# Kernel optimization log

Hardware: AMD Instinct MI355X
Metric: run time of the kernel (lower is better)

Reference implementation:

```python
"""Hybrid decoder residual block (1 layer): parallel short-gated-convolution and HGRN2 branches merged
by per-channel sigmoid gates (Griffin-style), a dense SwiGLU FFN, pre-RMSNorm, adaLN conditioning, final RMSNorm.

Inputs:  x (BATCH, SEQ, D_MODEL) float32, c (BATCH, D_MODEL) float32, plus per-layer parameters.
Output:  (BATCH, SEQ, D_MODEL).
"""
import jax, jax.numpy as jnp
from jax import lax
import numpy as np

D_MODEL = 2048
BATCH = 4
SEQ = 4096
DEPTH = 1

CONV_WIDTH = 3
D_CONV = D_MODEL // 2
HGRN_HEADS = 8
HGRN_DK = 128
HGRN_DV = (D_MODEL // 2) // HGRN_HEADS
D_HGRN_K = HGRN_HEADS * HGRN_DK
D_HGRN_V = HGRN_HEADS * HGRN_DV
CHUNK = 64
D_FF = ((8 * D_MODEL // 3 + 255) // 256) * 256
N_MOD = 6
EPS = 1e-6
SPLITS = (D_CONV, D_CONV, D_CONV, D_HGRN_K, D_HGRN_K, D_HGRN_V, D_HGRN_V, D_MODEL, D_MODEL)
D_IN = sum(SPLITS)


def rmsnorm(x, g):
    xf = x.astype(jnp.float32)
    y = xf * lax.rsqrt(jnp.mean(xf * xf, axis=-1, keepdims=True) + EPS)
    return (y * g.astype(jnp.float32)).astype(x.dtype)


def causal_depthwise_conv(u, w):
    s = u.shape[1]
    upad = jnp.pad(u, ((0, 0), (CONV_WIDTH - 1, 0), (0, 0)))
    y = w[0] * upad[:, 0:s]
    for k in range(1, CONV_WIDTH):
        y = y + w[k] * upad[:, k:k + s]
    return y


def to_chunks(t):
    b, s, h, d = t.shape
    return t.reshape(b, s // CHUNK, CHUNK, h, d).transpose(1, 0, 3, 2, 4)


def from_chunks(t):
    n, b, h, c, d = t.shape
    return t.transpose(1, 0, 3, 2, 4).reshape(b, n * c, h, d)


def hgrn2_chunked(q, k, v, log_f):
    """S_t = diag(f_t) S_{t-1} + k_t^T v_t,  o_t = q_t S_t  (per head), chunkwise.
    q, k, log_f: (B, S, H, DK) float32; v: (B, S, H, DV) float32. Returns (B, S, H, DV)."""
    qc, kc, vc = to_chunks(q), to_chunks(k), to_chunks(v)
    bc = jnp.cumsum(to_chunks(log_f), axis=3)
    causal = jnp.tril(jnp.ones((CHUNK, CHUNK), dtype=bool))[:, :, None]
    b_, h_ = q.shape[0], q.shape[2]
    s0 = jnp.zeros((b_, h_, HGRN_DK, HGRN_DV), jnp.float32)

    def step(state, xs):
        qi, ki, vi, bi = xs
        b_last = bi[:, :, -1:, :]
        o_inter = jnp.einsum('bhtk,bhkv->bhtv', qi * jnp.exp(bi), state)
        diff = bi[:, :, :, None, :] - bi[:, :, None, :, :]
        decay = jnp.exp(jnp.where(causal, diff, -jnp.inf))
        scores = jnp.einsum('bhtk,bhtsk,bhsk->bhts', qi, decay, ki)
        o_intra = jnp.einsum('bhts,bhsv->bhtv', scores, vi)
        new_state = (jnp.swapaxes(jnp.exp(b_last), -1, -2) * state
                     + jnp.einsum('bhsk,bhsv->bhkv', ki * jnp.exp(b_last - bi), vi))
        return new_state, o_inter + o_intra

    _, o = lax.scan(step, s0, (qc, kc, vc, bc))
    return from_chunks(o)


def setup_inputs(seed: int = 0) -> dict:
    key = jax.random.key(seed)
    ks = jax.random.split(key, 20)

    def nrm(k, shape, fan_in):
        return jax.random.normal(k, shape, jnp.float32) * (fan_in ** -0.5)

    def gain(k, shape):
        return 1.0 + 0.02 * jax.random.normal(k, shape, jnp.float32)

    return {
        "x": jax.random.normal(ks[0], (BATCH, SEQ, D_MODEL), jnp.float32),
        "c": jax.random.normal(ks[1], (BATCH, D_MODEL), jnp.float32),
        "w_ada": nrm(ks[2], (DEPTH, D_MODEL, N_MOD * D_MODEL), D_MODEL) * 0.5,
        "b_ada": 0.02 * jax.random.normal(ks[3], (DEPTH, N_MOD * D_MODEL), jnp.float32),
        "norm_mix_g": gain(ks[4], (DEPTH, D_MODEL)),
        "w_in": nrm(ks[5], (DEPTH, D_MODEL, D_IN), D_MODEL),
        "conv_w": nrm(ks[6], (DEPTH, CONV_WIDTH, D_CONV), CONV_WIDTH),
        "lb_param": jax.random.normal(ks[7], (DEPTH + 1, D_HGRN_K), jnp.float32),
        "gnorm_g": gain(ks[8], (DEPTH, HGRN_DV)),
        "w_conv_out": nrm(ks[9], (DEPTH, D_CONV, D_MODEL), D_CONV),
        "w_hgrn_out": nrm(ks[10], (DEPTH, D_HGRN_V, D_MODEL), D_HGRN_V),
        "w_o": nrm(ks[11], (DEPTH, D_MODEL, D_MODEL), D_MODEL),
        "norm_ffn_g": gain(ks[12], (DEPTH, D_MODEL)),
        "w_ffn_gate": nrm(ks[13], (DEPTH, D_MODEL, D_FF), D_MODEL),
        "w_ffn_up": nrm(ks[14], (DEPTH, D_MODEL, D_FF), D_MODEL),
        "w_ffn_down": nrm(ks[15], (DEPTH, D_FF, D_MODEL), D_FF),
        "norm_final_g": gain(ks[16], (D_MODEL,)),
    }


def reference(x, c, w_ada, b_ada, norm_mix_g, w_in, conv_w, lb_param, gnorm_g,
              w_conv_out, w_hgrn_out, w_o, norm_ffn_g, w_ffn_gate, w_ffn_up, w_ffn_down,
              norm_final_g):
    b, s, _ = x.shape
    lb_all = jnp.cumsum(jax.nn.softmax(lb_param.astype(jnp.float32), axis=0), axis=0)
    split_idx = list(np.cumsum(SPLITS)[:-1])
    c_act = jax.nn.silu(c)

    for l in range(DEPTH):
        mod = c_act @ w_ada[l] + b_ada[l]
        sh_m, sc_m, gt_m, sh_f, sc_f, gt_f = [m[:, None, :] for m in jnp.split(mod, N_MOD, axis=-1)]

        h = rmsnorm(x, norm_mix_g[l]) * (1.0 + sc_m) + sh_m
        proj = h @ w_in[l]
        a_b, a_c, a_x, q, f_logit, i_in, g_out, gate_a, gate_b = jnp.split(proj, split_idx, axis=-1)

        y_a = (a_b * causal_depthwise_conv(a_c * a_x, conv_w[l])) @ w_conv_out[l]

        lb = lb_all[l]
        f = lb + (1.0 - lb) * jax.nn.sigmoid(f_logit.astype(jnp.float32))
        qh = jax.nn.silu(q.astype(jnp.float32)).reshape(b, s, HGRN_HEADS, HGRN_DK)
        kh = (1.0 - f).reshape(b, s, HGRN_HEADS, HGRN_DK)
        log_f = jnp.log(f).reshape(b, s, HGRN_HEADS, HGRN_DK)
        vh = i_in.astype(jnp.float32).reshape(b, s, HGRN_HEADS, HGRN_DV)
        o = hgrn2_chunked(qh, kh, vh, log_f)
        o = rmsnorm(o, gnorm_g[l]) * jax.nn.silu(g_out.astype(jnp.float32)).reshape(b, s, HGRN_HEADS, HGRN_DV)
        y_b = o.reshape(b, s, D_HGRN_V).astype(x.dtype) @ w_hgrn_out[l]

        merged = jax.nn.sigmoid(gate_a) * y_a + jax.nn.sigmoid(gate_b) * y_b
        x = x + gt_m * (merged @ w_o[l])

        h2 = rmsnorm(x, norm_ffn_g[l]) * (1.0 + sc_f) + sh_f
        ff = (jax.nn.silu(h2 @ w_ffn_gate[l]) * (h2 @ w_ffn_up[l])) @ w_ffn_down[l]
        x = x + gt_f * ff

    return rmsnorm(x, norm_final_g)
```

## Files before the change

### kernel.hip

```cpp
#include <hip/hip_runtime.h>
#include <hip/hip_cooperative_groups.h>
#include <cstdio>
#include <cstdint>
namespace cg = cooperative_groups;

#ifndef MK_N_LAUNCHES
#define MK_N_LAUNCHES 1
#endif

#ifndef PROBE_DUP
#define PROBE_DUP -1
#endif

#define LAS __attribute__((address_space(3)))
typedef unsigned short bf16_t;
typedef short bf16x8 __attribute__((ext_vector_type(8)));
typedef float f32x4 __attribute__((ext_vector_type(4)));
typedef float f32x2 __attribute__((ext_vector_type(2)));
typedef unsigned u32x4 __attribute__((ext_vector_type(4)));
typedef unsigned u32x2 __attribute__((ext_vector_type(2)));
typedef unsigned short u16x4 __attribute__((ext_vector_type(4)));
typedef int i32x8 __attribute__((ext_vector_type(8)));
typedef int i32x4_ __attribute__((ext_vector_type(4)));

constexpr int D = 2048, BATCH = 4, SEQ = 4096, M = BATCH * SEQ;
constexpr int DC = 1024, HK = 1024, HV = 1024, NH = 8, CHUNK = 64, NCHUNK = SEQ / CHUNK;
constexpr int D_IN = 11264, D_FF = 5632, NMOD = 6 * D;
constexpr float EPS = 1e-6f;

constexpr size_t MiB = 1u << 20;
constexpr size_t WS_CTL = 0;
constexpr size_t CTL_MOD = 65536, CTL_RSS1 = 262144, CTL_RSS2 = 327680, CTL_ZERO_BYTES = 393216;
constexpr size_t CTL_LB = 393216, CTL_BIASGU = 397312;
constexpr int CW_BAR = 4096, CW_PANEL = 8192, CW_HEAD = 12288, CW_MODDONE = 14336, CW_XCCTAB = 14400;
constexpr size_t WS_WT_IN = 2 * MiB, WS_WT_GU = 46 * MiB, WS_WT_D = 90 * MiB, WS_WT_M = 112 * MiB, WS_WT_O = 120 * MiB;
constexpr size_t WS_H = 128 * MiB;
constexpr size_t WS_AB = 192 * MiB, WS_U = 224 * MiB, WS_Q = 256 * MiB, WS_V = 288 * MiB, WS_G = 320 * MiB, WS_LOGF = 352 * MiB, WS_ZO = 416 * MiB;
constexpr size_t WS_ACT = 192 * MiB;
constexpr size_t WS_X1 = 368 * MiB;
constexpr size_t WS_WT8 = 496 * MiB;
constexpr size_t WS_H8 = 416 * MiB;
constexpr size_t WS_END = 512 * MiB;

__device__ __forceinline__ float bf2f(unsigned h) { return __uint_as_float(h << 16); }
__device__ __forceinline__ unsigned cvt_pk_bf16(float lo, float hi) { unsigned r; asm volatile("v_cvt_pk_bf16_f32 %0, %1, %2" : "=v"(r) : "v"(lo), "v"(hi)); return r; }
__device__ __forceinline__ unsigned pack4_fp8(float a, float b, float c, float d) {
    a = __builtin_amdgcn_fmed3f(a, -448.f, 448.f); b = __builtin_amdgcn_fmed3f(b, -448.f, 448.f); c = __builtin_amdgcn_fmed3f(c, -448.f, 448.f); d = __builtin_amdgcn_fmed3f(d, -448.f, 448.f);
    int p = 0; p = __builtin_amdgcn_cvt_pk_fp8_f32(a, b, p, false); p = __builtin_amdgcn_cvt_pk_fp8_f32(c, d, p, true); return (unsigned)p; }
__device__ __forceinline__ float fast_rcp(float x) { return __builtin_amdgcn_rcpf(x); }
__device__ __forceinline__ float fast_exp(float x) { return __builtin_amdgcn_exp2f(x * 1.44269504089f); }
__device__ __forceinline__ float fast_log(float x) { return __builtin_amdgcn_logf(x) * 0.69314718056f; }
__device__ __forceinline__ float sigmoidf_(float x) { return fast_rcp(1.0f + fast_exp(-x)); }
__device__ __forceinline__ float siluf_(float x) { return x * sigmoidf_(x); }
__device__ __forceinline__ float wave_sum(float v) {
#pragma unroll
    for (int o = 1; o < 64; o <<= 1) v += __shfl_xor(v, o);
    return v;
}

namespace pg8 {
constexpr int BM = 256, BK = 64, HALF = 128, HTB = HALF * BK * 2, STAGE_BYTES = 8 * HTB, NXCD = 8, WGM = 8;
__host__ __device__ __forceinline__ int lds_byte(int r, int c) { return r * 128 + ((((c >> 3) ^ (r >> 1)) & 7) << 4) + (c & 7) * 2; }
__host__ __device__ __forceinline__ void stage_rc(int b, int& R, int& C) { R = b >> 7; C = ((((b >> 4) & 7) ^ (R >> 1)) & 7) * 8; }
__host__ __device__ __forceinline__ int perm32(int rho) { const int n = rho >> 4, i = rho & 15; return 8 * (i >> 2) + 4 * n + (i & 3); }

struct Unit { int pm, pn; };
struct Gemm { const bf16_t* A; const bf16_t* Bt; int M, N, K; };

struct StaticOrder {
    int nM, nN, nwg, G, c;
    __host__ __device__ void init(int M_, int N_, int G_, int c_) { nM = M_ / BM; nN = N_ / BM; nwg = nM * nN; G = G_; c = c_; }
    __host__ __device__ bool next(int i, Unit& u) const {
        const long L = (long)i * G + c; if (L >= nwg) return false;
        if (nN == 16 && nM == 64 && G == 256) {
            const int x = c & 7, j = c >> 3; u.pm = 8 * x + 4 * (i & 1) + (j & 3); u.pn = 8 * (i >> 1) + (j >> 2); return true; }
        if (nN == 28 && nM == 64 && G == 256) {
            const int x = c & 7, j = c >> 3;
            if (i < 6) { u.pm = 8 * x + 4 * (i & 1) + (j & 3); u.pn = 8 * (i >> 1) + (j >> 2); } else { u.pm = 8 * x + (j & 7); u.pn = 24 + (j >> 3); }
            return true; }
        if (nN == 44 && nM == 64 && G == 256) {
            const int x = c & 7, j = c >> 3;
            if (i < 10) { u.pm = 8 * x + 4 * (i & 1) + (j & 3); u.pn = 8 * (i >> 1) + (j >> 2); } else { u.pm = 8 * x + (j & 7); u.pn = 40 + (j >> 3); }
            return true; }
        if (nN == 8 && nM == 64 && G == 256) {
            const int x = c & 7, j = c >> 3; u.pm = 8 * x + 4 * i + (j & 3); u.pn = j >> 2; return true; }
        int wgid = (int)L; { const int q = nwg / NXCD, r = nwg % NXCD, xcd = wgid % NXCD, off = wgid / NXCD; wgid = (xcd < r ? xcd * (q + 1) : r * (q + 1) + (xcd - r) * q) + off; }
        const int nig = WGM * nN, gid = wgid / nig, fm = gid * WGM, gsz = (nM - fm) < WGM ? (nM - fm) : WGM;
        u.pm = fm + ((wgid % nig) % gsz); u.pn = (wgid % nig) / gsz; return true;
    }
};

template <class Epi, bool ALIGN_EPI, bool SP2, bool FP8 = false>
__device__ __forceinline__ void gemm_phase(LAS unsigned char* lds, const Gemm g, const StaticOrder& S, const Epi& E) {
    int tid_ = threadIdx.x; asm volatile("" : "+v"(tid_));
    const int tid = tid_, wid = __builtin_amdgcn_readfirstlane(tid >> 6), lane = tid & 63, wr = wid >> 2, wc = wid & 3, fr = lane & 15, fq = lane >> 4;
    const int K = g.K, nt = K / BK;
    unsigned voffA, voffB;
    { int R, C; stage_rc(tid * 16, R, C); const int Rb = (R & ~31) + perm32(R & 31);
        voffA = (unsigned)(R * K + C) * 2u; voffB = (unsigned)(Rb * K + C) * 2u; }
    const size_t qstep = (size_t)64 * K * 2;
    const size_t kstep = (size_t)(BK * 2);
    const size_t hstep = (size_t)HALF * K * 2;
    const size_t tstep = 2 * hstep;
    const unsigned ldsw = (unsigned)wid * 1024u;
    const int aoffk[2] = {lds_byte(wr * 64 + fr, fq * 8), lds_byte(wr * 64 + fr, 32 + fq * 8)}, boffk[2] = {lds_byte(wc * 32 + fr, fq * 8), lds_byte(wc * 32 + fr, 32 + fq * 8)};
#define PG8_SA(b, h) (((b) * 2 + (h)) * HTB)
#define PG8_SB(b, h) ((4 + (b) * 2 + (h)) * HTB)
#define PG8_STAGE(bufoff, gbase, voff) do { _Pragma("unroll") for (int _i = 0; _i < 2; ++_i) \
        __builtin_amdgcn_global_load_lds((const unsigned*)((const char*)(gbase) + _i * qstep + (voff)), (LAS unsigned*)(lds + (bufoff) + ldsw + _i * 8192), 16, 0, 0); } while (0)
#define PG8_LDA(dst, b, h) do { if constexpr (FP8) { _Pragma("unroll") for (int m = 0; m < 4; ++m) dst##8[m] = __builtin_shufflevector(*(const LAS i32x4_*)(lds + PG8_SA(b, h) + aoffk[0] + m * 2048), *(const LAS i32x4_*)(lds + PG8_SA(b, h) + aoffk[1] + m * 2048), 0, 1, 2, 3, 4, 5, 6, 7); } \
        else { _Pragma("unroll") for (int m = 0; m < 4; ++m) _Pragma("unroll") for (int k = 0; k < 2; ++k) dst[m][k] = *(const LAS bf16x8*)(lds + PG8_SA(b, h) + aoffk[k] + m * 2048); } } while (0)
#define PG8_LDB(dst, b, h) do { if constexpr (FP8) { _Pragma("unroll") for (int n = 0; n < 2; ++n) dst##8[n] = __builtin_shufflevector(*(const LAS i32x4_*)(lds + PG8_SB(b, h) + boffk[0] + n * 2048), *(const LAS i32x4_*)(lds + PG8_SB(b, h) + boffk[1] + n * 2048), 0, 1, 2, 3, 4, 5, 6, 7); } \
        else { _Pragma("unroll") for (int n = 0; n < 2; ++n) _Pragma("unroll") for (int k = 0; k < 2; ++k) dst[n][k] = *(const LAS bf16x8*)(lds + PG8_SB(b, h) + boffk[k] + n * 2048); } } while (0)
#define PG8_MMA(ai, bj, At, Bt) do { __builtin_amdgcn_s_setprio(1); \
        if constexpr (FP8) { _Pragma("unroll") for (int m = 0; m < 4; ++m) _Pragma("unroll") for (int n = 0; n < 2; ++n) \
            asm volatile("v_mfma_scale_f32_16x16x128_f8f6f4 %0, %1, %2, %0, %3, %3 op_sel_hi:[0,0,0]" : "+v"(acc[ai][bj][m][n]) : "v"(Bt##8[n]), "v"(At##8[m]), "v"(one_scale)); } \
        else { _Pragma("unroll") for (int m = 0; m < 4; ++m) _Pragma("unroll") for (int n = 0; n < 2; ++n) _Pragma("unroll") for (int k = 0; k < 2; ++k) \
            acc[ai][bj][m][n] = __builtin_amdgcn_mfma_f32_16x16x32_bf16(Bt[n][k], At[m][k], acc[ai][bj][m][n], 0, 0, 0); } \
        __builtin_amdgcn_s_setprio(0); } while (0)
#define PG8_WAIT_V(n) asm volatile("s_waitcnt vmcnt(" #n ")" ::: "memory")
#define PG8_WAIT_L(n) asm volatile("s_waitcnt lgkmcnt(" #n ")" ::: "memory")
#define PG8_BAR __builtin_amdgcn_s_barrier()
#define PG8_SCHED __builtin_amdgcn_sched_barrier(0)
    Unit cur, nxt; int ui = 0;
    if (!S.next(0, cur)) return;
    f32x4 acc[2][2][4][2];
#pragma unroll
    for (int a = 0; a < 2; ++a)
#pragma unroll
        for (int b = 0; b < 2; ++b)
#pragma unroll
            for (int m = 0; m < 4; ++m)
#pragma unroll
                for (int n = 0; n < 2; ++n) acc[a][b][m][n] = (f32x4){0.f, 0.f, 0.f, 0.f};
    const int one_scale = 0x7f7f7f7f;
    bf16x8 At[4][2], B0[2][2], B1[2][2]; i32x8 At8[4], B08[2], B18[2];
    const char* cA = (const char*)g.A + (size_t)cur.pm * tstep; const char* cB = (const char*)g.Bt + (size_t)cur.pn * tstep;
    if constexpr (SP2) {
        PG8_STAGE(PG8_SB(0, 0), cB, voffB); PG8_STAGE(PG8_SB(0, 1), cB + hstep, voffB); PG8_STAGE(PG8_SA(0, 0), cA, voffA); PG8_STAGE(PG8_SA(0, 1), cA + hstep, voffA);
        if (wr == 1) PG8_BAR;
        PG8_WAIT_V(2); PG8_BAR;
        PG8_STAGE(PG8_SB(1, 0), cB + kstep, voffB); PG8_STAGE(PG8_SA(1, 0), cA + kstep, voffA); PG8_STAGE(PG8_SB(1, 1), cB + hstep + kstep, voffB);
        PG8_WAIT_V(6); PG8_BAR;
    } else {
        PG8_STAGE(PG8_SB(0, 0), cB, voffB); PG8_STAGE(PG8_SA(0, 0), cA, voffA); PG8_STAGE(PG8_SB(0, 1), cB + hstep, voffB); PG8_STAGE(PG8_SA(0, 1), cA + hstep, voffA);
        if (wr == 1) PG8_BAR;
        PG8_WAIT_V(4); PG8_BAR;
        PG8_STAGE(PG8_SB(1, 0), cB + kstep, voffB); PG8_STAGE(PG8_SA(1, 0), cA + kstep, voffA); PG8_STAGE(PG8_SB(1, 1), cB + hstep + kstep, voffB);
        PG8_WAIT_V(6); PG8_BAR;
    }
    for (;;) {
        const bool has_next = S.next(ui + 1, nxt);
        const char* nA = has_next ? (const char*)g.A + (size_t)nxt.pm * tstep : cA; const char* nB = has_next ? (const char*)g.Bt + (size_t)nxt.pn * tstep : cB;
        for (int t = 0; t < nt; t += 2) {
            const bool last = (t == nt - 2);
            const char* a1 = cA + (size_t)(t + 1) * kstep;
            const char* a2 = last ? nA : cA + (size_t)(t + 2) * kstep; const char* b2 = last ? nB : cB + (size_t)(t + 2) * kstep;
            const char* a3 = a2 + kstep; const char* b3 = b2 + kstep;
            if constexpr (Epi::MIDK) { if (t == nt / 2) { int tl = threadIdx.x; asm volatile("" : "+v"(tl)); const int le = tl & 63; E.mid(acc, cur, wr, wc, le & 15, le >> 4); } }
            if constexpr (SP2) {
            PG8_LDB(B0, 0, 0); PG8_LDB(B1, 0, 1); PG8_SCHED; PG8_LDA(At, 0, 0); PG8_STAGE(PG8_SA(1, 1), a1 + hstep, voffA);
            PG8_WAIT_V(8); PG8_WAIT_L(0); PG8_BAR; PG8_MMA(0, 0, At, B0); PG8_MMA(0, 1, At, B1); PG8_BAR; PG8_SCHED;
            PG8_LDA(At, 0, 1); PG8_STAGE(PG8_SB(0, 0), b2, voffB); PG8_STAGE(PG8_SB(0, 1), b2 + hstep, voffB); PG8_STAGE(PG8_SA(0, 0), a2, voffA);
            PG8_WAIT_V(8); PG8_WAIT_L(0); PG8_BAR; PG8_MMA(1, 0, At, B0); PG8_MMA(1, 1, At, B1); PG8_BAR; PG8_SCHED;
            PG8_LDB(B0, 1, 0); PG8_LDB(B1, 1, 1); PG8_SCHED; PG8_LDA(At, 1, 0); PG8_STAGE(PG8_SA(0, 1), a2 + hstep, voffA);
            PG8_WAIT_V(8); PG8_WAIT_L(0); PG8_BAR; PG8_MMA(0, 0, At, B0); PG8_MMA(0, 1, At, B1); PG8_BAR; PG8_SCHED;
            PG8_LDA(At, 1, 1); PG8_STAGE(PG8_SB(1, 0), b3, voffB); PG8_STAGE(PG8_SB(1, 1), b3 + hstep, voffB); PG8_STAGE(PG8_SA(1, 0), a3, voffA);
            PG8_WAIT_V(8); PG8_WAIT_L(0); PG8_BAR; PG8_MMA(1, 0, At, B0); PG8_MMA(1, 1, At, B1); PG8_BAR; PG8_SCHED;
            } else {
            PG8_LDB(B0, 0, 0); PG8_SCHED; PG8_LDA(At, 0, 0); PG8_STAGE(PG8_SA(1, 1), a1 + hstep, voffA);
            PG8_WAIT_L(8); PG8_BAR; PG8_WAIT_L(0); PG8_MMA(0, 0, At, B0); PG8_BAR; PG8_SCHED;
            PG8_LDB(B1, 0, 1); PG8_STAGE(PG8_SB(0, 0), b2, voffB);
            PG8_BAR; PG8_WAIT_L(0); PG8_MMA(0, 1, At, B1); PG8_BAR;
            PG8_LDA(At, 0, 1); PG8_STAGE(PG8_SA(0, 0), a2, voffA);
            PG8_BAR; PG8_WAIT_L(0); PG8_MMA(1, 0, At, B0); PG8_BAR; PG8_SCHED;
            PG8_STAGE(PG8_SB(0, 1), b2 + hstep, voffB);
            PG8_WAIT_V(6); PG8_BAR; PG8_MMA(1, 1, At, B1); PG8_BAR;
            PG8_LDB(B0, 1, 0); PG8_SCHED; PG8_LDA(At, 1, 0); PG8_STAGE(PG8_SA(0, 1), a2 + hstep, voffA);
            PG8_WAIT_L(8); PG8_BAR; PG8_WAIT_L(0); PG8_MMA(0, 0, At, B0); PG8_BAR; PG8_SCHED;
            PG8_LDB(B1, 1, 1); PG8_STAGE(PG8_SB(1, 0), b3, voffB);
            PG8_BAR; PG8_WAIT_L(0); PG8_MMA(0, 1, At, B1); PG8_BAR;
            PG8_LDA(At, 1, 1); PG8_STAGE(PG8_SA(1, 0), a3, voffA);
            PG8_BAR; PG8_WAIT_L(0); PG8_MMA(1, 0, At, B0); PG8_BAR; PG8_SCHED;
            PG8_STAGE(PG8_SB(1, 1), b3 + hstep, voffB);
            PG8_WAIT_V(6); PG8_BAR; PG8_MMA(1, 1, At, B1); PG8_BAR;
            }
        }
        if constexpr (ALIGN_EPI) { if (wr == 0) PG8_BAR; }
        if constexpr (FP8) asm volatile("s_nop 15\n\ts_nop 15" ::: "memory");
        { int tl = threadIdx.x; asm volatile("" : "+v"(tl));
          const int le = tl & 63; E(acc, cur, wr, wc, le & 15, le >> 4); }
        if (!has_next) break;
#pragma unroll
        for (int a = 0; a < 2; ++a)
#pragma unroll
            for (int b = 0; b < 2; ++b)
#pragma unroll
                for (int m = 0; m < 4; ++m)
#pragma unroll
                    for (int n = 0; n < 2; ++n) acc[a][b][m][n] = (f32x4){0.f, 0.f, 0.f, 0.f};
        cur = nxt; cA = nA; cB = nB; ++ui;
        if constexpr (ALIGN_EPI) { if (wr == 1) PG8_BAR; }
    }
    PG8_WAIT_V(0);
    if constexpr (!ALIGN_EPI) { if (wr == 0) PG8_BAR; }
    PG8_BAR;
#undef PG8_SA
#undef PG8_SB
#undef PG8_STAGE
#undef PG8_LDA
#undef PG8_LDB
#undef PG8_MMA
#undef PG8_WAIT_V
#undef PG8_WAIT_L
#undef PG8_BAR
#undef PG8_SCHED
}

typedef f32x4 Acc[2][2][4][2];
__device__ __forceinline__ u32x4 pack8(const f32x4 v0, const f32x4 v1) {
    u32x4 w; w.x = cvt_pk_bf16(v0[0], v0[1]); w.y = cvt_pk_bf16(v0[2], v0[3]); w.z = cvt_pk_bf16(v1[0], v1[1]); w.w = cvt_pk_bf16(v1[2], v1[3]); return w;
}
__device__ __forceinline__ void unpack8(const u32x4 w, f32x4& v0, f32x4& v1) {
    v0[0] = __uint_as_float(w.x << 16); v0[1] = __uint_as_float(w.x & 0xffff0000u); v0[2] = __uint_as_float(w.y << 16); v0[3] = __uint_as_float(w.y & 0xffff0000u);
    v1[0] = __uint_as_float(w.z << 16); v1[1] = __uint_as_float(w.z & 0xffff0000u); v1[2] = __uint_as_float(w.w << 16); v1[3] = __uint_as_float(w.w & 0xffff0000u);
}

template <bool GATES> struct EpiIn {
    static constexpr bool MIDK = false;
    bf16_t *AB, *U, *Q, *V, *G, *R, *GB; float* LOGF; const float* lb; int pn_off; float ascale;
    __device__ __forceinline__ void mid(Acc&, const Unit&, int, int, int, int) const {}
    __device__ __forceinline__ void operator()(Acc& acc, const Unit& u, int wr, int wc, int fr, int fq) const {
        asm volatile("" : "+v"(fr), "+v"(fq));
        const int pn = u.pn + pn_off; const int row0 = u.pm * BM + wr * 64 + fr; const int cw = wc * 32 + 8 * fq;
        if (GATES) {
            const int col = 128 * pn + cw;
#pragma unroll
            for (int ai = 0; ai < 2; ++ai)
#pragma unroll
                for (int m = 0; m < 4; ++m) { const size_t o = (size_t)(row0 + ai * HALF + m * 16) * D + col;
                    f32x4 r[2], gbv[2];
#pragma unroll
                    for (int n = 0; n < 2; ++n)
#pragma unroll
                        for (int j = 0; j < 4; ++j) { float a = acc[ai][0][m][n][j] * ascale, b = acc[ai][1][m][n][j] * ascale;
                            a = fminf(fmaxf(a, -30.f), 30.f); b = fminf(fmaxf(b, -30.f), 30.f);
                            const float ea = 1.0f + fast_exp(-a), eb = 1.0f + fast_exp(-b); const float ia = fast_rcp(ea), ib = fast_rcp(eb);
                            r[n][j] = eb * ia; gbv[n][j] = ib; }
                    *(u32x4*)(R + o) = pack8(r[0], r[1]); *(u32x4*)(GB + o) = pack8(gbv[0], gbv[1]); }
        } else if (!GATES && pn >= 20 && pn < 28) {
            const int col = 128 * (pn - 20) + cw;
#pragma unroll
            for (int ai = 0; ai < 2; ++ai)
#pragma unroll
                for (int m = 0; m < 4; ++m) { const size_t o = (size_t)(row0 + ai * HALF + m * 16) * DC + col;
                    *(u32x4*)(U + o) = pack8(acc[ai][0][m][0] * acc[ai][1][m][0], acc[ai][0][m][1] * acc[ai][1][m][1]); }
        } else if (!GATES && pn >= 36 && pn < 40) {
            const int colt = 256 * (pn - 36) + cw;
#pragma unroll
            for (int bj = 0; bj < 2; ++bj) { const int col = colt + bj * HALF;
                const f32x4 l0 = *(const f32x4*)(lb + col), l1 = *(const f32x4*)(lb + col + 4);
#pragma unroll
                for (int ai = 0; ai < 2; ++ai)
#pragma unroll
                    for (int m = 0; m < 4; ++m) { float* o = LOGF + (size_t)(row0 + ai * HALF + m * 16) * HK + col; f32x4 y0, y1;
#pragma unroll
                        for (int j = 0; j < 4; ++j) { y0[j] = fast_log(l0[j] + (1.0f - l0[j]) * sigmoidf_(acc[ai][bj][m][0][j])); y1[j] = fast_log(l1[j] + (1.0f - l1[j]) * sigmoidf_(acc[ai][bj][m][1][j])); }
                        *(f32x4*)o = y0; *(f32x4*)(o + 4) = y1; } }
        } else if (!GATES) {
            bf16_t* dst; int colt; bool act;
            if (pn < 20) { dst = AB; colt = 256 * (pn - 16); act = false; }
            else if (pn < 32) { dst = Q; colt = 256 * (pn - 28); act = true; }
            else if (pn < 36) { dst = G; colt = 256 * (pn - 32); act = true; }
            else { dst = V; colt = 256 * (pn - 40); act = false; }
            colt += cw;
#pragma unroll
            for (int ai = 0; ai < 2; ++ai)
#pragma unroll
                for (int m = 0; m < 4; ++m) { bf16_t* rowp = dst + (size_t)(row0 + ai * HALF + m * 16) * 1024 + colt;
#pragma unroll
                    for (int bj = 0; bj < 2; ++bj) { f32x4 v0 = acc[ai][bj][m][0], v1 = acc[ai][bj][m][1];
                        if (act) {
#pragma unroll
                            for (int j = 0; j < 4; ++j) { v0[j] = siluf_(v0[j]); v1[j] = siluf_(v1[j]); } }
                        *(u32x4*)(rowp + bj * HALF) = pack8(v0, v1); } }
        }
    }
};

struct EpiMerge {
    static constexpr bool MIDK = true;
    const bf16_t *R, *GB; bf16_t* MG;
    __device__ __forceinline__ void mid(Acc& acc, const Unit& u, int wr, int wc, int fr, int fq) const {
        asm volatile("" : "+v"(fr), "+v"(fq));
        const int row0 = u.pm * BM + wr * 64 + fr, col0 = u.pn * BM + wc * 32 + 8 * fq;
#pragma unroll
        for (int ai = 0; ai < 2; ++ai)
#pragma unroll
            for (int m = 0; m < 4; ++m) { const bf16_t* rp = R + (size_t)(row0 + ai * HALF + m * 16) * D + col0;
#pragma unroll
                for (int bj = 0; bj < 2; ++bj) { const u32x4 w = *(const u32x4*)(rp + bj * HALF); f32x4 r0, r1; unpack8(w, r0, r1);
                    acc[ai][bj][m][0] *= r0; acc[ai][bj][m][1] *= r1; } }
    }
    __device__ __forceinline__ void operator()(Acc& acc, const Unit& u, int wr, int wc, int fr, int fq) const {
        asm volatile("" : "+v"(fr), "+v"(fq));
        const int row0 = u.pm * BM + wr * 64 + fr, col0 = u.pn * BM + wc * 32 + 8 * fq;
        u32x4 gb[2][2];
        { const size_t o = (size_t)row0 * D + col0; gb[0][0] = *(const u32x4*)(GB + o); gb[0][1] = *(const u32x4*)(GB + o + HALF); }
#pragma unroll
        for (int it = 0; it < 8; ++it) { const int ai = it >> 2, m = it & 3; const size_t o = (size_t)(row0 + ai * HALF + m * 16) * D + col0;
            if (it < 7) { const size_t o2 = (size_t)(row0 + ((it + 1) >> 2) * HALF + ((it + 1) & 3) * 16) * D + col0; gb[(it + 1) & 1][0] = *(const u32x4*)(GB + o2); gb[(it + 1) & 1][1] = *(const u32x4*)(GB + o2 + HALF); }
#pragma unroll
            for (int bj = 0; bj < 2; ++bj) { f32x4 g0, g1; unpack8(gb[it & 1][bj], g0, g1);
                *(u32x4*)(MG + o + bj * HALF) = pack8(acc[ai][bj][m][0] * g0, acc[ai][bj][m][1] * g1); } }
    }
};

struct EpiWo {
    static constexpr bool MIDK = false;
    const float* x; const float* mod; const float* gffn; bf16_t* X1; bf16_t* X1S; float* rss; float amul;
    __device__ __forceinline__ void mid(Acc&, const Unit&, int, int, int, int) const {}
    __device__ __forceinline__ void operator()(Acc& acc, const Unit& u, int wr, int wc, int fr, int fq) const {
        asm volatile("" : "+v"(fr), "+v"(fq));
        const int row0 = u.pm * BM + wr * 64 + fr, col0 = u.pn * BM + wc * 32 + 8 * fq; const int b = u.pm >> 4;
        const float* mb = mod + (size_t)b * NMOD;
        f32x4 gt[2][2], gm[2][2];
#pragma unroll
        for (int bj = 0; bj < 2; ++bj)
#pragma unroll
            for (int n = 0; n < 2; ++n) { const int c = col0 + bj * HALF + 4 * n; gt[bj][n] = *(const f32x4*)(mb + 2 * D + c);
                const f32x4 s = *(const f32x4*)(mb + 4 * D + c), gg = *(const f32x4*)(gffn + c); gm[bj][n] = gg * (s + 1.0f); }
        f32x4 xb[2][4];
        { const size_t o = (size_t)row0 * D + col0;
#pragma unroll
          for (int q = 0; q < 4; ++q) xb[0][q] = *(const f32x4*)(x + o + (q >> 1) * HALF + 4 * (q & 1)); }
#pragma unroll
        for (int it = 0; it < 8; ++it) { const int ai = it >> 2, m = it & 3; const int row = row0 + ai * HALF + m * 16; const size_t o = (size_t)row * D + col0; float ss = 0.f;
            if (it < 7) { const size_t o2 = (size_t)(row0 + ((it + 1) >> 2) * HALF + ((it + 1) & 3) * 16) * D + col0;
#pragma unroll
                for (int q = 0; q < 4; ++q) xb[(it + 1) & 1][q] = *(const f32x4*)(x + o2 + (q >> 1) * HALF + 4 * (q & 1)); }
#pragma unroll
            for (int bj = 0; bj < 2; ++bj) { f32x4 v[2];
#pragma unroll
                for (int n = 0; n < 2; ++n) { v[n] = xb[it & 1][bj * 2 + n] + gt[bj][n] * acc[ai][bj][m][n];
                    ss += (v[n][0] * v[n][0] + v[n][1] * v[n][1]) + (v[n][2] * v[n][2] + v[n][3] * v[n][3]); }
                *(u32x4*)(X1 + o + bj * HALF) = pack8(v[0], v[1]);
                *(u32x4*)(X1S + o + bj * HALF) = pack8(v[0] * gm[bj][0], v[1] * gm[bj][1]); }
            ss += __shfl_xor(ss, 16); ss += __shfl_xor(ss, 32);
            if (fq == 0) atomicAdd(rss + row, ss * amul); }
    }
};

struct EpiFfn {
    static constexpr bool MIDK = false;
    const float* rss; const float* bias; bf16_t* ACT;
    __device__ __forceinline__ void mid(Acc&, const Unit&, int, int, int, int) const {}
    __device__ __forceinline__ void operator()(Acc& acc, const Unit& u, int wr, int wc, int fr, int fq) const {
        asm volatile("" : "+v"(fr), "+v"(fq));
        const int row0 = u.pm * BM + wr * 64 + fr, cw = wc * 32 + 8 * fq; const int b = u.pm >> 4;
        const float* bb = bias + (size_t)b * (2 * D_FF) + u.pn * BM + cw;
        f32x4 bg[2], bu[2];
#pragma unroll
        for (int n = 0; n < 2; ++n) { bg[n] = *(const f32x4*)(bb + 4 * n); bu[n] = *(const f32x4*)(bb + HALF + 4 * n); }
        float rs[8];
#pragma unroll
        for (int it = 0; it < 8; ++it) rs[it] = rss[row0 + (it >> 2) * HALF + (it & 3) * 16];
#pragma unroll
        for (int it = 0; it < 8; ++it) rs[it] = rsqrtf(rs[it] * (1.0f / D) + EPS);
#pragma unroll
        for (int ai = 0; ai < 2; ++ai)
#pragma unroll
            for (int m = 0; m < 4; ++m) { const int row = row0 + ai * HALF + m * 16; const float rstd = rs[ai * 4 + m]; f32x4 o[2];
#pragma unroll
                for (int n = 0; n < 2; ++n)
#pragma unroll
                    for (int j = 0; j < 4; ++j) { const float gv = rstd * acc[ai][0][m][n][j] + bg[n][j], uv = rstd * acc[ai][1][m][n][j] + bu[n][j]; o[n][j] = siluf_(gv) * uv; }
                *(u32x4*)(ACT + (size_t)row * D_FF + u.pn * HALF + cw) = pack8(o[0], o[1]); }
    }
};

struct EpiDown {
    static constexpr bool MIDK = false;
    const bf16_t* X1; const float* mod; const float* gfin; float* out; float* rss; unsigned* cnt; float amul; int fused;
    __device__ __forceinline__ void mid(Acc&, const Unit&, int, int, int, int) const {}
    __device__ __forceinline__ void operator()(Acc& acc, const Unit& u, int wr, int wc, int fr, int fq) const {
        asm volatile("" : "+v"(fr), "+v"(fq));
        const int row0 = u.pm * BM + wr * 64 + fr, col0 = u.pn * BM + wc * 32 + 8 * fq; const int b = u.pm >> 4;
        const float* mb = mod + (size_t)b * NMOD + 5 * D;
        { f32x4 gt[2][2];
#pragma unroll
          for (int bj = 0; bj < 2; ++bj)
#pragma unroll
            for (int n = 0; n < 2; ++n) gt[bj][n] = *(const f32x4*)(mb + col0 + bj * HALF + 4 * n);
          u32x4 xb[2][2];
          { const size_t o = (size_t)row0 * D + col0; xb[0][0] = *(const u32x4*)(X1 + o); xb[0][1] = *(const u32x4*)(X1 + o + HALF); }
#pragma unroll
          for (int ai = 0; ai < 2; ++ai)
#pragma unroll
            for (int m = 0; m < 4; ++m) { const int it = ai * 4 + m; const int row = row0 + ai * HALF + m * 16; float ss = 0.f;
                if (it < 7) { const size_t o2 = (size_t)(row0 + ((it + 1) >> 2) * HALF + ((it + 1) & 3) * 16) * D + col0;
                    xb[(it + 1) & 1][0] = *(const u32x4*)(X1 + o2); xb[(it + 1) & 1][1] = *(const u32x4*)(X1 + o2 + HALF); }
#pragma unroll
                for (int bj = 0; bj < 2; ++bj) { f32x4 xv[2]; unpack8(xb[it & 1][bj], xv[0], xv[1]);
#pragma unroll
                    for (int n = 0; n < 2; ++n) { const f32x4 v = xv[n] + gt[bj][n] * acc[ai][bj][m][n];
                        acc[ai][bj][m][n] = v; ss += (v[0] * v[0] + v[1] * v[1]) + (v[2] * v[2] + v[3] * v[3]); } }
                ss += __shfl_xor(ss, 16); ss += __shfl_xor(ss, 32);
                if (fq == 0) atomicAdd(rss + row, ss * amul); } }
        if (!fused) {
#pragma unroll
            for (int ai = 0; ai < 2; ++ai)
#pragma unroll
                for (int m = 0; m < 4; ++m) { const size_t o = (size_t)(row0 + ai * HALF + m * 16) * D + col0;
#pragma unroll
                    for (int bj = 0; bj < 2; ++bj)
#pragma unroll
                        for (int n = 0; n < 2; ++n) *(f32x4*)(out + o + bj * HALF + 4 * n) = acc[ai][bj][m][n]; }
            return;
        }
        asm volatile("s_waitcnt vmcnt(0)" ::: "memory");
        __builtin_amdgcn_s_barrier();
        if (threadIdx.x == 0) {
            unsigned* cw = cnt + 64 * u.pm;
            __hip_atomic_fetch_add(cw, 1u, __ATOMIC_RELAXED, __HIP_MEMORY_SCOPE_AGENT);
            unsigned sp = 0;
            while (__hip_atomic_load(cw, __ATOMIC_RELAXED, __HIP_MEMORY_SCOPE_AGENT) < 8u) { __builtin_amdgcn_s_sleep(1); if (++sp > (1u << 22)) break; }
            asm volatile("s_waitcnt vmcnt(0)" ::: "memory");
        }
        __builtin_amdgcn_s_barrier();
        asm volatile("" ::: "memory");
        f32x4 gf[2][2];
#pragma unroll
        for (int bj = 0; bj < 2; ++bj)
#pragma unroll
            for (int n = 0; n < 2; ++n) gf[bj][n] = *(const f32x4*)(gfin + col0 + bj * HALF + 4 * n);
#pragma unroll
        for (int ai = 0; ai < 2; ++ai)
#pragma unroll
            for (int m = 0; m < 4; ++m) { const int row = row0 + ai * HALF + m * 16; const size_t o = (size_t)row * D + col0;
                const float rstd = rsqrtf(__hip_atomic_load(rss + row, __ATOMIC_RELAXED, __HIP_MEMORY_SCOPE_AGENT) * (1.0f / D) + EPS);
#pragma unroll
                for (int bj = 0; bj < 2; ++bj)
#pragma unroll
                    for (int n = 0; n < 2; ++n) *(f32x4*)(out + o + bj * HALF + 4 * n) = acc[ai][bj][m][n] * rstd * gf[bj][n]; }
    }
};
}

constexpr int NWAVES = 8, NTHREADS = NWAVES * 64;
constexpr int LDS_BYTES = 147456;
constexpr int MISC_OFF = LDS_BYTES - 64;

struct Args {
    const float* in[17]; float* out; unsigned char* ws; int ph_lo, ph_hi;
};

struct Frame {
    LAS unsigned char* lds;
    int tid, lane, wave, vcu, G;
};
#define WSF(off) ((float*)(A.ws + (off)))
#define WSB(off) ((bf16_t*)(A.ws + (off)))

template <bool BIAS = false>
__device__ __forceinline__ void p0_transpose_item(const float* W, int N, bf16_t* WT, int ldk, int koff, int drow0, LAS float* scr, int k0, int n0, int lane, const LAS f32x4* shf = nullptr, float* bias = nullptr) {
    f32x4 bacc = {0.f, 0.f, 0.f, 0.f};
#pragma unroll 8
    for (int i = 0; i < 32; ++i) { const int kk = 2 * i + (lane >> 5); const float v = __builtin_nontemporal_load(W + (size_t)(k0 + kk) * N + n0 + (lane & 31)); scr[kk * 33 + (lane & 31)] = v;
        if constexpr (BIAS) bacc += shf[k0 + kk] * v; }
    if constexpr (BIAS) {
#pragma unroll
        for (int b = 0; b < 4; ++b) bacc[b] += __shfl_xor(bacc[b], 32);
        const int hb = lane >> 5; float* bp = bias + (size_t)(2 * hb) * (2 * D_FF) + drow0 + (lane & 31);
        atomicAdd(bp, hb ? bacc[2] : bacc[0]); atomicAdd(bp + 2 * D_FF, hb ? bacc[3] : bacc[1]); }
    asm volatile("s_waitcnt lgkmcnt(0)" ::: "memory");
    const int c = lane & 7;
#pragma unroll
    for (int j = 0; j < 4; ++j) { const int n = (lane >> 3) + 8 * j; const LAS float* s = scr + (8 * c) * 33 + n;
        u32x4 o; o.x = cvt_pk_bf16(s[0 * 33], s[1 * 33]); o.y = cvt_pk_bf16(s[2 * 33], s[3 * 33]); o.z = cvt_pk_bf16(s[4 * 33], s[5 * 33]); o.w = cvt_pk_bf16(s[6 * 33], s[7 * 33]);
        *(u32x4*)(WT + (size_t)(drow0 + n) * ldk + koff + k0 + 8 * c) = o; }
    asm volatile("s_waitcnt lgkmcnt(0)" ::: "memory");
}
__device__ __forceinline__ void p0_transpose_item_fp8(const float* W, int N, unsigned char* WT8, int ldk, int drow0, LAS float* scr, int k0, int n0, int lane) {
#pragma unroll 8
    for (int i = 0; i < 32; ++i) { const int kk = 2 * i + (lane >> 5); scr[kk * 33 + (lane & 31)] = __builtin_nontemporal_load(W + (size_t)(k0 + kk) * N + n0 + (lane & 31)); }
    asm volatile("s_waitcnt lgkmcnt(0)" ::: "memory");
    const int c = lane & 3;
#pragma unroll
    for (int j = 0; j < 2; ++j) { const int n = (lane >> 2) + 16 * j; const LAS float* s = scr + (16 * c) * 33 + n; u32x4 o;
        o.x = pack4_fp8(s[0 * 33] * 64.f, s[1 * 33] * 64.f, s[2 * 33] * 64.f, s[3 * 33] * 64.f); o.y = pack4_fp8(s[4 * 33] * 64.f, s[5 * 33] * 64.f, s[6 * 33] * 64.f, s[7 * 33] * 64.f);
        o.z = pack4_fp8(s[8 * 33] * 64.f, s[9 * 33] * 64.f, s[10 * 33] * 64.f, s[11 * 33] * 64.f); o.w = pack4_fp8(s[12 * 33] * 64.f, s[13 * 33] * 64.f, s[14 * 33] * 64.f, s[15 * 33] * 64.f);
        *(u32x4*)(WT8 + (size_t)(drow0 + n) * ldk + k0 + 16 * c) = o; }
    asm volatile("s_waitcnt lgkmcnt(0)" ::: "memory");
}
__device__ __forceinline__ int pair_row(int c, int second) { return 256 * (c >> 7) + 128 * second + (c & 127); }
__device__ __forceinline__ int win_dest_row(int c) {
    if (c < 1024) return 4096 + c;
    if (c < 2048) return 5120 + pair_row(c - 1024, 0);
    if (c < 3072) return 5120 + pair_row(c - 2048, 1);
    if (c < 4096) return 7168 + (c - 3072);
    if (c < 5120) return 9216 + (c - 4096);
    if (c < 6144) return 10240 + (c - 5120);
    if (c < 7168) return 8192 + (c - 6144);
    if (c < 9216) return pair_row(c - 7168, 0);
    return pair_row(c - 9216, 1);
}

__device__ __forceinline__ void phase1_rows(Frame& F, const Args& A);
__device__ __forceinline__ void phase0(Frame& F, const Args& A, float amul, bool fused) {
    const float* c_in = A.in[1]; const float* w_ada = A.in[2]; const float* b_ada = A.in[3]; const float* lb_param = A.in[7];
    float* MOD = WSF(CTL_MOD); float* LBp = WSF(CTL_LB);
    LAS float* sc = (LAS float*)(F.lds);
    LAS float* red = (LAS float*)(F.lds + 32768);
    for (int i = F.tid; i < BATCH * D; i += NTHREADS) { const float v = c_in[i]; sc[i] = v / (1.0f + __expf(-v)); }
    __syncthreads();
    for (int it = F.vcu; it < 768; it += F.G) {
        const int cb = it % 48, kc = it / 48; const int k0 = kc * 128 + F.wave * 16, col = cb * 256 + F.lane * 4;
        f32x4 a[4] = {{0.f, 0.f, 0.f, 0.f}, {0.f, 0.f, 0.f, 0.f}, {0.f, 0.f, 0.f, 0.f}, {0.f, 0.f, 0.f, 0.f}};
#pragma unroll 4
        for (int kk = 0; kk < 16; ++kk) { const f32x4 w4 = __builtin_nontemporal_load((const f32x4*)(w_ada + (size_t)(k0 + kk) * NMOD + col));
#pragma unroll
            for (int b = 0; b < 4; ++b) a[b] += w4 * sc[b * D + k0 + kk]; }
#pragma unroll
        for (int b = 0; b < 4; ++b) *(LAS f32x4*)(red + (F.wave * 4 + b) * 256 + F.lane * 4) = a[b];
        __syncthreads();
#pragma unroll
        for (int r = 0; r < 2; ++r) { const int o = F.tid + r * NTHREADS, b = o >> 8, ci = o & 255; float s = 0.f;
#pragma unroll
            for (int w = 0; w < 8; ++w) s += red[(w * 4 + b) * 256 + ci];
            if (kc == 0) s += b_ada[cb * 256 + ci];
            atomicAdd(MOD + (size_t)b * NMOD + cb * 256 + ci, s * amul); }
        __syncthreads();
    }
    if (fused) { asm volatile("s_waitcnt vmcnt(0)" ::: "memory"); __syncthreads();
        if (F.tid == 0)
            __hip_atomic_fetch_add((unsigned*)A.ws + CW_MODDONE, 1u, __ATOMIC_RELAXED, __HIP_MEMORY_SCOPE_AGENT); }
    if (F.vcu == F.G - 1) for (int i = F.tid; i < HK; i += NTHREADS) LBp[i] = 1.0f / (1.0f + __expf(lb_param[HK + i] - lb_param[i]));
    LAS float* scr = (LAS float*)(F.lds + 65536 + F.wave * 8448);
    const int gw = F.vcu * NWAVES + F.wave, NGW = F.G * NWAVES;
    constexpr int I_IN = (D / 64) * (7168 / 32), I_G8 = (D / 64) * (4096 / 32), I_G = (D / 64) * (D_FF / 32), I_D = (D_FF / 64) * (D / 32), I_C = (DC / 64) * (D / 32), I_O = (D / 64) * (D / 32);
    constexpr int NITEMS = I_IN + I_G8 + 2 * I_G + I_D + 2 * I_C + I_O;
    int it = gw;
    for (; it < I_D + I_O + 2 * I_C; it += NGW) {
        int r = it;
        if (r < I_D) { const int nb = D / 32, k0 = 64 * (r / nb), n0 = 32 * (r % nb); p0_transpose_item(A.in[15], D, WSB(WS_WT_D), D_FF, 0, n0, scr, k0, n0, F.lane); continue; } r -= I_D;
        if (r < I_O) { const int nb = D / 32, k0 = 64 * (r / nb), n0 = 32 * (r % nb); p0_transpose_item(A.in[11], D, WSB(WS_WT_O), D, 0, n0, scr, k0, n0, F.lane); continue; } r -= I_O;
        if (r < I_C) { const int nb = D / 32, k0 = 64 * (r / nb), n0 = 32 * (r % nb); p0_transpose_item(A.in[9], D, WSB(WS_WT_M), D, 0, n0, scr, k0, n0, F.lane); continue; } r -= I_C;
        { const int nb = D / 32, k0 = 64 * (r / nb), n0 = 32 * (r % nb); p0_transpose_item(A.in[10], D, WSB(WS_WT_M), D, DC, n0, scr, k0, n0, F.lane); }
    }
    const LAS f32x4* shf = (const LAS f32x4*)(F.lds);
    if (fused) { __syncthreads();
        if (F.tid == 0) { unsigned* cw = (unsigned*)A.ws + CW_MODDONE; unsigned sp = 0;
            while (__hip_atomic_load(cw, __ATOMIC_RELAXED, __HIP_MEMORY_SCOPE_AGENT) < (unsigned)F.G) { __builtin_amdgcn_s_sleep(2); if (++sp > (1u << 22)) break; }
            __builtin_amdgcn_fence(__ATOMIC_ACQUIRE, "agent"); asm volatile("s_waitcnt vmcnt(0)" ::: "memory"); }
        __syncthreads();
        for (int i = F.tid; i < D; i += NTHREADS) { f32x4 v; v[0] = MOD[0 * (size_t)NMOD + 3 * D + i]; v[1] = MOD[1 * (size_t)NMOD + 3 * D + i]; v[2] = MOD[2 * (size_t)NMOD + 3 * D + i]; v[3] = MOD[3 * (size_t)NMOD + 3 * D + i];
            ((LAS f32x4*)(F.lds))[i] = v; }
        __syncthreads(); }
    for (; it < NITEMS; it += NGW) {
        int r = it;
        if (fused) { int q = r - (I_D + I_O + 2 * I_C);
            if (q < I_G) { const int nb = D_FF / 32, k0 = 64 * (q / nb), n0 = 32 * (q % nb); p0_transpose_item<true>(A.in[13], D_FF, WSB(WS_WT_GU), D, 0, pair_row(n0, 0), scr, k0, n0, F.lane, shf, WSF(CTL_BIASGU)); continue; } q -= I_G;
            if (q < I_G) { const int nb = D_FF / 32, k0 = 64 * (q / nb), n0 = 32 * (q % nb); p0_transpose_item<true>(A.in[14], D_FF, WSB(WS_WT_GU), D, 0, pair_row(n0, 1), scr, k0, n0, F.lane, shf, WSF(CTL_BIASGU)); continue; } }
        if (r < I_D) { const int nb = D / 32, k0 = 64 * (r / nb), n0 = 32 * (r % nb); p0_transpose_item(A.in[15], D, WSB(WS_WT_D), D_FF, 0, n0, scr, k0, n0, F.lane); continue; } r -= I_D;
        if (r < I_O) { const int nb = D / 32, k0 = 64 * (r / nb), n0 = 32 * (r % nb); p0_transpose_item(A.in[11], D, WSB(WS_WT_O), D, 0, n0, scr, k0, n0, F.lane); continue; } r -= I_O;
        if (r < I_C) { const int nb = D / 32, k0 = 64 * (r / nb), n0 = 32 * (r % nb); p0_transpose_item(A.in[9], D, WSB(WS_WT_M), D, 0, n0, scr, k0, n0, F.lane); continue; } r -= I_C;
        if (r < I_C) { const int nb = D / 32, k0 = 64 * (r / nb), n0 = 32 * (r % nb); p0_transpose_item(A.in[10], D, WSB(WS_WT_M), D, DC, n0, scr, k0, n0, F.lane); continue; } r -= I_C;
        if (r < I_G) { const int nb = D_FF / 32, k0 = 64 * (r / nb), n0 = 32 * (r % nb); p0_transpose_item(A.in[13], D_FF, WSB(WS_WT_GU), D, 0, pair_row(n0, 0), scr, k0, n0, F.lane); continue; } r -= I_G;
        if (r < I_G) { const int nb = D_FF / 32, k0 = 64 * (r / nb), n0 = 32 * (r % nb); p0_transpose_item(A.in[14], D_FF, WSB(WS_WT_GU), D, 0, pair_row(n0, 1), scr, k0, n0, F.lane); continue; } r -= I_G;
        if (r < I_G8) { const int nb = 4096 / 32, k0 = 64 * (r / nb), n0 = 7168 + 32 * (r % nb); p0_transpose_item_fp8(A.in[5], D_IN, A.ws + WS_WT8, D, win_dest_row(n0), scr, k0, n0, F.lane); continue; } r -= I_G8;
        { const int nb = 7168 / 32, k0 = 64 * (r / nb), n0 = 32 * (r % nb); p0_transpose_item(A.in[5], D_IN, WSB(WS_WT_IN), D, 0, win_dest_row(n0), scr, k0, n0, F.lane); }
    }
    if (fused) { __syncthreads(); phase1_rows(F, A); }
}

__device__ __forceinline__ void phase1_rows(Frame& F, const Args& A) {
    const float* x = A.in[0]; const float* g_mix = A.in[4]; const float* MOD = WSF(CTL_MOD); bf16_t* H = WSB(WS_H); unsigned char* H8 = A.ws + WS_H8;
    LAS float* PA = (LAS float*)(F.lds);
    LAS float* PB = (LAS float*)(F.lds + 32768);
    for (int i = F.tid; i < BATCH * D; i += NTHREADS) { const int b = i >> 11, col = i & (D - 1); const float* mb = MOD + (size_t)b * NMOD;
        PA[i] = g_mix[col] * (1.0f + mb[D + col]); PB[i] = mb[col]; }
    __syncthreads();
    const int gw = F.vcu * NWAVES + F.wave, NGW = F.G * NWAVES;
    for (int m = gw; m < M; m += NGW) {
        const int b = m >> 12; const f32x4* xr = (const f32x4*)(x + (size_t)m * D) + F.lane;
        f32x4 v[8]; float s = 0.f;
#pragma unroll
        for (int j = 0; j < 8; ++j) { v[j] = __builtin_nontemporal_load(xr + 64 * j); s += (v[j][0] * v[j][0] + v[j][1] * v[j][1]) + (v[j][2] * v[j][2] + v[j][3] * v[j][3]); }
        const float rstd = rsqrtf(wave_sum(s) * (1.0f / D) + EPS);
        u32x2* o8 = (u32x2*)(H + (size_t)m * D) + F.lane; unsigned* o4 = (unsigned*)(H8 + (size_t)m * D) + F.lane;
#pragma unroll
        for (int j = 0; j < 8; ++j) { const f32x4 a = *(const LAS f32x4*)(PA + b * D + 256 * j + 4 * F.lane), sh = *(const LAS f32x4*)(PB + b * D + 256 * j + 4 * F.lane);
            const f32x4 h = v[j] * rstd * a + sh; u32x2 w; w.x = cvt_pk_bf16(h[0], h[1]); w.y = cvt_pk_bf16(h[2], h[3]); o8[64 * j] = w; o4[64 * j] = pack4_fp8(h[0], h[1], h[2], h[3]); }
    }
}
__device__ __forceinline__ void phase_biasgu(Frame& F, const Args& A) {
    const float* MOD = WSF(CTL_MOD); float* BIASGU = WSF(CTL_BIASGU); const bf16_t* WT_GU = WSB(WS_WT_GU);
    LAS float* PS = (LAS float*)(F.lds + 65536);
    for (int i = F.tid; i < BATCH * D; i += NTHREADS) { const int b = i >> 11, col = i & (D - 1); PS[i] = MOD[(size_t)b * NMOD + 3 * D + col]; }
    __syncthreads();
    const int gw = F.vcu * NWAVES + F.wave, NGW = F.G * NWAVES;
    for (int n = gw; n < 2 * D_FF; n += NGW) {
        const u32x4* wr_ = (const u32x4*)(WT_GU + (size_t)n * D) + F.lane;
        float a[4] = {0.f, 0.f, 0.f, 0.f};
#pragma unroll
        for (int j = 0; j < 4; ++j) { const u32x4 w = wr_[64 * j]; f32x4 w0, w1; pg8::unpack8(w, w0, w1); const int k = 512 * j + 8 * F.lane;
#pragma unroll
            for (int b = 0; b < 4; ++b) { const f32x4 s0 = *(const LAS f32x4*)(PS + b * D + k), s1 = *(const LAS f32x4*)(PS + b * D + k + 4);
                a[b] += (w0[0] * s0[0] + w0[1] * s0[1]) + (w0[2] * s0[2] + w0[3] * s0[3]) + (w1[0] * s1[0] + w1[1] * s1[1]) + (w1[2] * s1[2] + w1[3] * s1[3]); } }
#pragma unroll
        for (int b = 0; b < 4; ++b) { const float t = wave_sum(a[b]); if (F.lane == 0) BIASGU[(size_t)b * (2 * D_FF) + n] = t; }
    }
    __syncthreads();
}
__device__ __forceinline__ void phase1(Frame& F, const Args& A) { phase1_rows(F, A); __syncthreads(); phase_biasgu(F, A); }

constexpr int RS = 272, RS_V = 272;
constexpr int SC_RAWSZ = 21632, SC_RAWL = 17408, SC_AIMG = 3 * SC_RAWSZ, SC_DEC = SC_AIMG + 2 * 2304;
struct ScanRegs { u32x4 v0, v1; f32x4 lf; };
__device__ __forceinline__ void scan_load(ScanRegs& R, const bf16_t* vg, const float* lg, int chunk, int tid) {
    const size_t r0 = (size_t)chunk * CHUNK;
    R.v0 = *(const u32x4*)(vg + (r0 + (tid >> 4)) * HV + (tid & 15) * 8);
    R.v1 = *(const u32x4*)(vg + (r0 + 32 + (tid >> 4)) * HV + (tid & 15) * 8);
    if (tid < 256) R.lf = *(const f32x4*)(lg + (r0 + (tid >> 2)) * HK + (tid & 3) * 4);
}
__device__ __forceinline__ void scan_write(const ScanRegs& R, LAS unsigned char* L, int slot, int tid) {
    LAS unsigned char* base = L + slot * SC_RAWSZ;
    *(LAS u32x4*)(base + (tid >> 4) * RS_V + (tid & 15) * 16) = R.v0;
    *(LAS u32x4*)(base + (32 + (tid >> 4)) * RS_V + (tid & 15) * 16) = R.v1;
    if (tid < 256) { const int t = tid >> 2, cq = tid & 3;
#pragma unroll
        for (int i = 0; i < 4; ++i) *(LAS float*)(base + SC_RAWL + (4 * cq + i) * 264 + 4 * t) = R.lf[i]; }
}
#define DPP_SHR(x, n) __int_as_float(__builtin_amdgcn_update_dpp(0, __float_as_int(x), 0x110 | (n), 0xf, 0xf, true))
__device__ __forceinline__ f32x2 scan_aread(LAS unsigned char* L, int slot, int w, int lane) {
    return *(const LAS f32x2*)(L + slot * SC_RAWSZ + SC_RAWL + (2 * w + (lane >> 5)) * 264 + 8 * (lane & 31));
}
__device__ __forceinline__ void scan_apart(LAS unsigned char* L, const f32x2 lf, int p, int w, int lane) {
    const int c = 2 * w + (lane >> 5), tt = lane & 31; const bool hi = (lane & 32) != 0;
    float x = lf.x + lf.y;
    x += DPP_SHR(x, 1); x += DPP_SHR(x, 2); x += DPP_SHR(x, 4); x += DPP_SHR(x, 8);
    const float r0 = __int_as_float(__builtin_amdgcn_readlane(__float_as_int(x), 15)), r1 = __int_as_float(__builtin_amdgcn_readlane(__float_as_int(x), 47));
    if (lane & 16) x += hi ? r1 : r0;
    const float b0 = __int_as_float(__builtin_amdgcn_readlane(__float_as_int(x), 31)), b1 = __int_as_float(__builtin_amdgcn_readlane(__float_as_int(x), 63));
    const float blast = hi ? b1 : b0;
    const float bc1 = x, bc0 = x - lf.y;
    const float k0 = (1.0f - fast_exp(lf.x)) * fast_exp(blast - bc0), k1 = (1.0f - fast_exp(lf.y)) * fast_exp(blast - bc1);
    *(LAS unsigned*)(L + SC_AIMG + p * 2304 + c * 144 + 4 * tt) = cvt_pk_bf16(k0, k1);
    if (tt == 31) *(LAS float*)(L + SC_DEC + p * 64 + 4 * c) = fast_exp(blast);
}
__device__ __forceinline__ void scan_item(Frame& F, const float* LOGF, const bf16_t* V, bf16_t* SST, int item) {
    const int b = item >> 6, h = (item >> 3) & 7, ks = item & 7;
    const int tid = F.tid, lane = F.lane, w = F.wave, l15 = lane & 15, g = lane >> 4;
    LAS unsigned char* L = F.lds;
    const float* lg = LOGF + (size_t)(b * SEQ) * HK + h * 128 + ks * 16;
    const bf16_t* vg = V + (size_t)(b * SEQ) * HV + h * 128;
    bf16_t* sp = SST + ((size_t)((b * NH + h) * NCHUNK) * 128 + 16 * w + l15) * 128 + ks * 16 + 4 * g;
    ScanRegs R0, R1, R2, R3, R4, R5;
    R0.lf = (f32x4){0.f, 0.f, 0.f, 0.f}; R1.lf = R0.lf; R2.lf = R0.lf; R3.lf = R0.lf; R4.lf = R0.lf; R5.lf = R0.lf;
    scan_load(R4, vg, lg, 0, tid); scan_load(R5, vg, lg, 1, tid);
    scan_load(R0, vg, lg, 2, tid); scan_load(R1, vg, lg, 3, tid); scan_load(R2, vg, lg, 4, tid); scan_load(R3, vg, lg, 5, tid);
    scan_write(R4, L, 0, tid); scan_write(R5, L, 1, tid);
    scan_load(R4, vg, lg, 6, tid);
    __syncthreads();
    scan_apart(L, scan_aread(L, 0, w, lane), 0, w, lane);
    __syncthreads();
    f32x4 S = {0.f, 0.f, 0.f, 0.f};
    int n = 0, s0 = 0, s1 = 1, s2 = 2;
    const unsigned voff = (unsigned)((8 * g + (l15 >> 2)) * RS_V + 32 * w + 8 * (lane & 3));
#define SCAN_STEP(Ra, Rc) do { \
        scan_load(Rc, vg, lg, (n + 7 < NCHUNK ? n + 7 : NCHUNK - 1), tid); \
        { u32x2 wv; wv.x = cvt_pk_bf16(S[0], S[1]); wv.y = cvt_pk_bf16(S[2], S[3]); *(u32x2*)(sp + (size_t)n * 128 * 128) = wv; } \
        const f32x2 lfn = scan_aread(L, s1, w, lane); \
        { const int p = n & 1; const LAS unsigned char* ai = L + SC_AIMG + p * 2304 + l15 * 144 + 16 * g; \
          const bf16x8 A0 = *(const LAS bf16x8*)ai, A1 = *(const LAS bf16x8*)(ai + 64); \
          const f32x4 dec = *(const LAS f32x4*)(L + SC_DEC + p * 64 + 16 * g); \
          const unsigned vb = (unsigned)(uintptr_t)(L + s0 * SC_RAWSZ) + voff; \
          u32x2 t00, t01, t10, t11; \
          asm volatile("ds_read_b64_tr_b16 %0, %4\n\tds_read_b64_tr_b16 %1, %4 offset:1088\n\tds_read_b64_tr_b16 %2, %4 offset:8704\n\tds_read_b64_tr_b16 %3, %4 offset:9792\n\ts_waitcnt lgkmcnt(0)" \
                       : "=&v"(t00), "=&v"(t01), "=&v"(t10), "=&v"(t11) : "v"(vb) : "memory"); \
          const u32x4 q0 = {t00.x, t00.y, t01.x, t01.y}, q1 = {t10.x, t10.y, t11.x, t11.y}; \
          f32x4 Cin = S * dec; \
          Cin = __builtin_amdgcn_mfma_f32_16x16x32_bf16(A0, __builtin_bit_cast(bf16x8, q0), Cin, 0, 0, 0); \
          S = __builtin_amdgcn_mfma_f32_16x16x32_bf16(A1, __builtin_bit_cast(bf16x8, q1), Cin, 0, 0, 0); } \
        scan_apart(L, lfn, (n + 1) & 1, w, lane); \
        scan_write(Ra, L, s2, tid); \
        __syncthreads(); \
        { const int t_ = s0; s0 = s1; s1 = s2; s2 = t_; ++n; } } while (0)
    for (int it = 0; it < 10; ++it) { SCAN_STEP(R0, R5); SCAN_STEP(R1, R0); SCAN_STEP(R2, R1); SCAN_STEP(R3, R2); SCAN_STEP(R4, R3); SCAN_STEP(R5, R4); }
    SCAN_STEP(R0, R5); SCAN_STEP(R1, R0); SCAN_STEP(R2, R1);
#undef SCAN_STEP
    { u32x2 wv; wv.x = cvt_pk_bf16(S[0], S[1]); wv.y = cvt_pk_bf16(S[2], S[3]); *(u32x2*)(sp + (size_t)n * 128 * 128) = wv; }
    __syncthreads();
}
__device__ __forceinline__ void phase3a(Frame& F, const Args& A) {
    for (int it = F.vcu; it < BATCH * NH * 8; it += F.G) scan_item(F, WSF(WS_LOGF), WSB(WS_V), WSB(WS_H), it);
}

constexpr int L_QT = 0, L_KB = 17408, L_VS = 34816, L_QA = 52224, L_SC = 95744, L_TOT = 104960, L_RR = 107008, L_SSQ = 109056, SCS = 144;
struct OutPtrs { const float* LOGF; const bf16_t *Q, *V, *GO, *SST; const float* gnorm; bf16_t* ZO; const bf16_t *U, *AB; const float* conv_w; };
struct OutRegs { f32x2 lf[8]; unsigned qq[8]; u32x4 vv[2]; bf16x8 SA[4]; u32x4 cu0[2], cu1[2], cu2[2], cab[2]; u32x2 go[4]; };
__device__ __forceinline__ void out_ld1(OutRegs& R, const OutPtrs& P, int item, int tid, int lane, int w) {
    const int b = item >> 9, h = (item >> 6) & 7, n = item & 63; const size_t row0 = (size_t)b * SEQ + (size_t)n * CHUNK;
    const float* lfp = P.LOGF + (row0 + 8 * w) * HK + h * 128 + 2 * lane; const bf16_t* qp = P.Q + (row0 + 8 * w) * HK + h * 128 + 2 * lane;
#pragma unroll
    for (int i = 0; i < 8; ++i) { R.lf[i] = *(const f32x2*)(lfp + (size_t)i * HK); R.qq[i] = *(const unsigned*)(qp + (size_t)i * HK); }
#pragma unroll
    for (int j = 0; j < 2; ++j) { const int id = tid + 512 * j, r = id >> 4, ch = id & 15; R.vv[j] = *(const u32x4*)(P.V + (row0 + r) * HV + h * 128 + ch * 8); }
}
__device__ __forceinline__ void out_ldS(OutRegs& R, const OutPtrs& P, int item, int lane, int w) {
    const bf16_t* sp = P.SST + ((size_t)item * 128 + 16 * w + (lane & 15)) * 128 + 8 * (lane >> 4);
#pragma unroll
    for (int ks = 0; ks < 4; ++ks) R.SA[ks] = *(const bf16x8*)(sp + 32 * ks);
}
__device__ __forceinline__ void out_ldC(OutRegs& R, const OutPtrs& P, int item, int tid) {
    const int b = item >> 9, h = (item >> 6) & 7, n = item & 63; const size_t row0 = (size_t)b * SEQ + (size_t)n * CHUNK; const u32x4 z4 = {0u, 0u, 0u, 0u};
#pragma unroll
    for (int j = 0; j < 2; ++j) { const int r = (tid >> 4) + 32 * j, t = n * CHUNK + r; const size_t o = (row0 + r) * DC + h * 128 + (tid & 15) * 8;
        R.cu2[j] = *(const u32x4*)(P.U + o); R.cu1[j] = t >= 1 ? *(const u32x4*)(P.U + o - DC) : z4; R.cu0[j] = t >= 2 ? *(const u32x4*)(P.U + o - 2 * DC) : z4; R.cab[j] = *(const u32x4*)(P.AB + o); }
}
__device__ __forceinline__ void out_ldG(OutRegs& R, const OutPtrs& P, int item, int lane, int w) {
    const int b = item >> 9, h = (item >> 6) & 7, n = item & 63; const size_t row0 = (size_t)b * SEQ + (size_t)n * CHUNK;
#pragma unroll
    for (int tb = 0; tb < 4; ++tb) R.go[tb] = *(const u32x2*)(P.GO + (row0 + 16 * tb + (lane & 15)) * HV + h * 128 + 16 * w + 4 * (lane >> 4));
}
__device__ __forceinline__ void out_items(Frame& F, const OutPtrs& P, int first, int count, int stride) {
    const int tid = F.tid, lane = F.lane, w = F.wave, l15 = lane & 15, g = lane >> 4;
    LAS unsigned char* L = F.lds;
    if (count <= 0) return;
    OutRegs R;
    out_ld1(R, P, first, tid, lane, w); out_ldC(R, P, first, tid); out_ldS(R, P, first, lane, w); out_ldG(R, P, first, lane, w);
    for (int q = 0; q < count; ++q) {
    const int item = first + q * stride, nitem = item + stride; const bool more = (q + 1 < count);
    const int b = item >> 9, h = (item >> 6) & 7, n = item & 63;
    const size_t row0 = (size_t)b * SEQ + (size_t)n * CHUNK;
    {
#pragma unroll
      for (int j = 0; j < 2; ++j) { const int id = tid + 512 * j, r = id >> 4, ch = id & 15; *(LAS u32x4*)(L + L_VS + r * RS + ch * 16) = R.vv[j]; }
      f32x2 bc[8]; f32x2 run = {0.f, 0.f};
#pragma unroll
      for (int i = 0; i < 8; ++i) { run += R.lf[i]; bc[i] = run; }
      *(LAS f32x2*)(L + L_TOT + (w * 128 + 2 * lane) * 4) = run;
      __syncthreads();
      f32x2 off = {0.f, 0.f}, rown = {0.f, 0.f}, rj[3] = {{0.f, 0.f}, {0.f, 0.f}, {0.f, 0.f}}; const int tb = w >> 1;
      { f32x2 pacc = {0.f, 0.f};
#pragma unroll
        for (int j = 0; j < 8; ++j) { pacc += *(const LAS f32x2*)(L + L_TOT + (j * 128 + 2 * lane) * 4);
            if (j < w) off = pacc;
            if ((j & 1) == 0) { if (j == 2 * tb) rown = pacc; if ((j >> 1) < 3 && (j >> 1) < tb) rj[j >> 1] = pacc; } } }
      const f32x2 er = {fast_exp(rown.x), fast_exp(rown.y)};
      f32x2 ej[3];
#pragma unroll
      for (int j = 0; j < 3; ++j) { ej[j].x = fast_exp(rown.x - rj[j].x); ej[j].y = fast_exp(rown.y - rj[j].y); }
      const int pd = tb * (tb + 1) / 2 + tb, rb = 8 * (w & 1);
#pragma unroll
      for (int i = 0; i < 8; ++i) { const int t = 8 * w + i;
          const f32x2 bb = bc[i] + off; const f32x2 qv = {__uint_as_float(R.qq[i] << 16), __uint_as_float(R.qq[i] & 0xffff0000u)};
          const f32x2 E = {fast_exp(bb.x - rown.x), fast_exp(bb.y - rown.y)}; const f32x2 Ei = {fast_rcp(E.x), fast_rcp(E.y)};
          const f32x2 kk = {1.0f - fast_exp(R.lf[i].x), 1.0f - fast_exp(R.lf[i].y)};
          const f32x2 qe = qv * E;
          *(LAS unsigned*)(L + L_QT + t * RS + 4 * lane) = cvt_pk_bf16(qe.x * er.x, qe.y * er.y);
          *(LAS unsigned*)(L + L_KB + t * RS + 4 * lane) = cvt_pk_bf16(kk.x * Ei.x, kk.y * Ei.y);
          *(LAS unsigned*)(L + L_QA + (pd * 16 + rb + i) * RS + 4 * lane) = cvt_pk_bf16(qe.x, qe.y);
#pragma unroll
          for (int j = 0; j < 3; ++j) if (j < tb) *(LAS unsigned*)(L + L_QA + ((tb * (tb + 1) / 2 + j) * 16 + rb + i) * RS + 4 * lane) = cvt_pk_bf16(qe.x * ej[j].x, qe.y * ej[j].y); }
      if (more) out_ld1(R, P, nitem, tid, lane, w);
      { const int c8 = h * 128 + (tid & 15) * 8; f32x4 w0[2], w1[2], w2[2];
#pragma unroll
        for (int qq2 = 0; qq2 < 2; ++qq2) { w0[qq2] = *(const f32x4*)(P.conv_w + c8 + 4 * qq2); w1[qq2] = *(const f32x4*)(P.conv_w + DC + c8 + 4 * qq2); w2[qq2] = *(const f32x4*)(P.conv_w + 2 * DC + c8 + 4 * qq2); }
#pragma unroll
        for (int j = 0; j < 2; ++j) { const int r = (tid >> 4) + 32 * j;
            f32x4 a0, a1, b0, b1, c0, c1, d0, d1; pg8::unpack8(R.cu0[j], a0, a1); pg8::unpack8(R.cu1[j], b0, b1); pg8::unpack8(R.cu2[j], c0, c1); pg8::unpack8(R.cab[j], d0, d1);
            const f32x4 z0 = d0 * (w0[0] * a0 + w1[0] * b0 + w2[0] * c0), z1 = d1 * (w0[1] * a1 + w1[1] * b1 + w2[1] * c1);
            *(u32x4*)(P.ZO + (row0 + r) * D + c8) = pg8::pack8(z0, z1); } }
      if (more) out_ldC(R, P, nitem, tid);
      __syncthreads(); }
    for (int p = w; p < 10; p += 8) {
        const int i = p < 1 ? 0 : (p < 3 ? 1 : (p < 6 ? 2 : 3)), j = p - i * (i + 1) / 2;
        f32x4 a = {0.f, 0.f, 0.f, 0.f};
#pragma unroll
        for (int ks = 0; ks < 4; ++ks) { const bf16x8 ka = *(const LAS bf16x8*)(L + L_KB + (16 * j + l15) * RS + 64 * ks + 16 * g), qb = *(const LAS bf16x8*)(L + L_QA + (p * 16 + l15) * RS + 64 * ks + 16 * g);
            a = __builtin_amdgcn_mfma_f32_16x16x32_bf16(ka, qb, a, 0, 0, 0); }
        if (i == j) {
#pragma unroll
            for (int r = 0; r < 4; ++r) if (4 * g + r > l15) a[r] = 0.f; }
        u32x2 wv; wv.x = cvt_pk_bf16(a[0], a[1]); wv.y = cvt_pk_bf16(a[2], a[3]);
        *(LAS u32x2*)(L + L_SC + (16 * i + l15) * SCS + (16 * j + 4 * g) * 2) = wv;
    }
    if (w == 2 || w == 3) { const int i = (w == 2) ? 0 : 2, j = i + 1; const u32x2 z = {0u, 0u}; *(LAS u32x2*)(L + L_SC + (16 * i + l15) * SCS + (16 * j + 4 * g) * 2) = z; }
    __syncthreads();
    f32x4 o[4];
#pragma unroll
    for (int tb = 0; tb < 4; ++tb) { o[tb] = (f32x4){0.f, 0.f, 0.f, 0.f};
#pragma unroll
        for (int ks = 0; ks < 4; ++ks) { const bf16x8 qb = *(const LAS bf16x8*)(L + L_QT + (16 * tb + l15) * RS + 64 * ks + 16 * g);
            o[tb] = __builtin_amdgcn_mfma_f32_16x16x32_bf16(R.SA[ks], qb, o[tb], 0, 0, 0); } }
    if (more) out_ldS(R, P, nitem, lane, w);
    {
      const unsigned vb = (unsigned)(uintptr_t)(L + L_VS) + (unsigned)((8 * g + (l15 >> 2)) * RS + 32 * w + 8 * (lane & 3));
      u32x2 t00, t01, t10, t11;
      asm volatile("ds_read_b64_tr_b16 %0, %4\n\tds_read_b64_tr_b16 %1, %4 offset:1088\n\tds_read_b64_tr_b16 %2, %4 offset:8704\n\tds_read_b64_tr_b16 %3, %4 offset:9792\n\ts_waitcnt lgkmcnt(0)"
                   : "=&v"(t00), "=&v"(t01), "=&v"(t10), "=&v"(t11) : "v"(vb) : "memory");
      bf16x8 VA0, VA1;
      { u32x4 q0 = {t00.x, t00.y, t01.x, t01.y}, q1 = {t10.x, t10.y, t11.x, t11.y}; VA0 = __builtin_bit_cast(bf16x8, q0); VA1 = __builtin_bit_cast(bf16x8, q1); }
#pragma unroll
      for (int tb = 0; tb < 4; ++tb) { const bf16x8 s0 = *(const LAS bf16x8*)(L + L_SC + (16 * tb + l15) * SCS + 16 * g);
          o[tb] = __builtin_amdgcn_mfma_f32_16x16x32_bf16(VA0, s0, o[tb], 0, 0, 0);
          if (tb >= 2) { const bf16x8 s1 = *(const LAS bf16x8*)(L + L_SC + (16 * tb + l15) * SCS + 64 + 16 * g); o[tb] = __builtin_amdgcn_mfma_f32_16x16x32_bf16(VA1, s1, o[tb], 0, 0, 0); } } }
#pragma unroll
    for (int tb = 0; tb < 4; ++tb) { float s = (o[tb][0] * o[tb][0] + o[tb][1] * o[tb][1]) + (o[tb][2] * o[tb][2] + o[tb][3] * o[tb][3]);
        s += __shfl_xor(s, 16); s += __shfl_xor(s, 32);
        if (g == 0) ((LAS float*)(L + L_SSQ))[(16 * tb + l15) * 8 + w] = s; }
    __syncthreads();
    const f32x4 gn = *(const f32x4*)(P.gnorm + 16 * w + 4 * g);
#pragma unroll
    for (int tb = 0; tb < 4; ++tb) { const int t = 16 * tb + l15;
        const f32x4 s0 = *(const LAS f32x4*)(L + L_SSQ + t * 32), s1 = *(const LAS f32x4*)(L + L_SSQ + t * 32 + 16);
        const float rstd = rsqrtf(((s0[0] + s0[1]) + (s0[2] + s0[3]) + (s1[0] + s1[1]) + (s1[2] + s1[3])) * (1.0f / 128.0f) + EPS);
        const u32x2 gv = R.go[tb];
        const float g0 = __uint_as_float(gv.x << 16), g1 = __uint_as_float(gv.x & 0xffff0000u), g2 = __uint_as_float(gv.y << 16), g3 = __uint_as_float(gv.y & 0xffff0000u);
        u32x2 wv; wv.x = cvt_pk_bf16(o[tb][0] * rstd * gn[0] * g0, o[tb][1] * rstd * gn[1] * g1); wv.y = cvt_pk_bf16(o[tb][2] * rstd * gn[2] * g2, o[tb][3] * rstd * gn[3] * g3);
        *(u32x2*)(P.ZO + (row0 + t) * D + DC + h * 128 + 16 * w + 4 * g) = wv; }
    if (more) out_ldG(R, P, nitem, lane, w);
    __syncthreads();
    }
}
__device__ __forceinline__ void phase3b(Frame& F, const Args& A) {
    const OutPtrs P{WSF(WS_LOGF), WSB(WS_Q), WSB(WS_V), WSB(WS_G), WSB(WS_H), A.in[8], WSB(WS_ZO), WSB(WS_U), WSB(WS_AB), A.in[6]};
    const int total = BATCH * NH * NCHUNK;
    out_items(F, P, F.vcu, F.vcu < total ? (total - F.vcu + F.G - 1) / F.G : 0, F.G);
}
__device__ __forceinline__ void phase3ab_fused(Frame& F, const Args& A, unsigned myx1) {
    const int item = F.vcu;
    unsigned pv = myx1;
    if (F.wave == 0 && F.lane < 8) pv = __hip_atomic_load((unsigned*)A.ws + CW_XCCTAB + (item & ~7) + F.lane, __ATOMIC_RELAXED, __HIP_MEMORY_SCOPE_AGENT);
    scan_item(F, WSF(WS_LOGF), WSB(WS_V), WSB(WS_H), item);
    asm volatile("s_waitcnt vmcnt(0)" ::: "memory");
    __syncthreads();
    const bool same_xcd = (__ballot(pv != myx1) == 0ull);
    if (F.tid == 0) { unsigned* cw = (unsigned*)A.ws + CW_HEAD + 64 * (item >> 3);
        if (!same_xcd) { __builtin_amdgcn_fence(__ATOMIC_RELEASE, "agent"); asm volatile("s_waitcnt vmcnt(0)" ::: "memory"); }
        __hip_atomic_fetch_add(cw, 1u, __ATOMIC_RELAXED, __HIP_MEMORY_SCOPE_AGENT);
        unsigned sp = 0;
        while (__hip_atomic_load(cw, __ATOMIC_RELAXED, __HIP_MEMORY_SCOPE_AGENT) < 8u) { __builtin_amdgcn_s_sleep(2); if (++sp > (1u << 22)) break; }
        __builtin_amdgcn_fence(__ATOMIC_ACQUIRE, "agent"); asm volatile("s_waitcnt vmcnt(0)" ::: "memory"); }
    __syncthreads();
    const OutPtrs P{WSF(WS_LOGF), WSB(WS_Q), WSB(WS_V), WSB(WS_G), WSB(WS_H), A.in[8], WSB(WS_ZO), WSB(WS_U), WSB(WS_AB), A.in[6]};
    const int bh = item >> 3, ks = item & 7;
#ifdef PROBE_P3X
    for (int rep = 0; rep <= PROBE_P3X; ++rep) { __syncthreads(); out_items(F, P, bh * NCHUNK + ks * 8, 8, 1); }
#else
    out_items(F, P, bh * NCHUNK + ks * 8, 8, 1);
#endif
}

__device__ __forceinline__ void phase8(Frame& F, const Args& A) {
    const float* g_final = A.in[16]; const float* RSS2 = WSF(CTL_RSS2); float* out = A.out;
    const int gw = F.vcu * NWAVES + F.wave, NGW = F.G * NWAVES;
    f32x4 gf[8];
#pragma unroll
    for (int j = 0; j < 8; ++j) gf[j] = *((const f32x4*)g_final + F.lane + 64 * j);
    for (int m = gw; m < M; m += NGW) {
        const float rstd = rsqrtf(RSS2[m] * (1.0f / D) + EPS);
        f32x4* xr = (f32x4*)(out + (size_t)m * D) + F.lane;
#pragma unroll
        for (int j = 0; j < 8; ++j) xr[64 * j] = xr[64 * j] * rstd * gf[j];
    }
}

#define XB_TMO      128
#define XB_XCNT(j)  (256  + 64 * (j))
#define XB_XSUB(j)  (1280 + 64 * (j))
#define XB_XGEN(j)  (2304 + 64 * (j))
#define XB_TOP      3328
#define XB_TOPGEN   3392
#define XCD_BAR_WORDS 3456
#define XB_SPIN_CAP (1u << 18)
__device__ __forceinline__ unsigned xb_ld(unsigned* p)              { return __hip_atomic_load(p, __ATOMIC_RELAXED, __HIP_MEMORY_SCOPE_AGENT); }
__device__ __forceinline__ unsigned xb_add(unsigned* p, unsigned v) { return __hip_atomic_fetch_add(p, v, __ATOMIC_RELAXED, __HIP_MEMORY_SCOPE_AGENT); }
__device__ __forceinline__ unsigned xb_xcc_id() { return (unsigned)__builtin_amdgcn_s_getreg((3 << 11) | 20) & 0xFu; }
#define XB_SPIN(cond, bar) do { unsigned _sp = 0; while (cond) { __builtin_amdgcn_s_sleep(1); \
    if ((++_sp & 255u) == 0u) { if (xb_ld(&(bar)[XB_TMO])) break; if (_sp > XB_SPIN_CAP) { atomicAdd(&(bar)[XB_TMO], 1u); break; } } } } while (0)
struct XcdBarrier { unsigned* bar; unsigned x; volatile LAS unsigned* st; };
__device__ __forceinline__ XcdBarrier xcd_barrier_post(unsigned* bar, volatile LAS unsigned* st) {
    XcdBarrier b; b.bar = bar; b.x = xb_xcc_id(); b.st = st;
    if (threadIdx.x == 0) (void)xb_add(&bar[XB_XCNT(b.x)], 1u);
    return b;
}
__device__ __forceinline__ void xcd_barrier_complete(unsigned* bar, unsigned x, unsigned& nloc, unsigned& nx) {
    const unsigned G = gridDim.x * gridDim.y * gridDim.z;
    unsigned sum, cnt, mine, sp = 0u;
    for (;;) {
        sum = 0u; cnt = 0u; mine = 0u;
#pragma unroll
        for (unsigned j = 0; j < 16; ++j) { const unsigned c = xb_ld(&bar[XB_XCNT(j)]); sum += c; cnt += (c > 0u) ? 1u : 0u; mine = (j == x) ? c : mine; }
        if (sum == G) break;
        __builtin_amdgcn_s_sleep(1);
        if ((++sp & 255u) == 0u) { if (xb_ld(&bar[XB_TMO])) break; if (sp > XB_SPIN_CAP) { atomicAdd(&bar[XB_TMO], 1u); break; } }
    }
    nloc = mine > 0u ? mine : 1u; nx = cnt > 0u ? cnt : 1u;
}
__device__ __forceinline__ void xcd_barrier(const XcdBarrier& b) {
    asm volatile("s_waitcnt vmcnt(0)" ::: "memory");
    __syncthreads();
    if (threadIdx.x == 0) {
        unsigned* bar = b.bar;
        __builtin_amdgcn_s_waitcnt(0);
        unsigned nloc = b.st[0], nx = b.st[1];
        if (nloc == 0u) { xcd_barrier_complete(bar, b.x, nloc, nx); b.st[0] = nloc; b.st[1] = nx; }
        const unsigned old = xb_add(&bar[XB_XSUB(b.x)], 1u);
        const unsigned gen = old / nloc;
        if (old + 1u == (gen + 1u) * nloc) {
            __builtin_amdgcn_fence(__ATOMIC_RELEASE, "agent");
            asm volatile("s_waitcnt vmcnt(0)" ::: "memory");
            const unsigned og = xb_add(&bar[XB_TOP], 1u);
            const unsigned tg = og / nx;
            if (og + 1u == (tg + 1u) * nx) xb_add(&bar[XB_TOPGEN], 1u);
            else XB_SPIN(xb_ld(&bar[XB_TOPGEN]) == tg, bar);
            __builtin_amdgcn_fence(__ATOMIC_ACQUIRE, "agent");
            xb_add(&bar[XB_XGEN(b.x)], 1u);
            asm volatile("s_waitcnt vmcnt(0)" ::: "memory");
        } else {
            XB_SPIN(xb_ld(&bar[XB_XGEN(b.x)]) == gen, bar);
            __builtin_amdgcn_fence(__ATOMIC_ACQUIRE, "agent");
            asm volatile("s_waitcnt vmcnt(0)" ::: "memory");
        }
    }
    __syncthreads();
}
#ifndef MK_USE_CG
#define MK_USE_CG 0
#endif
#if MK_USE_CG
#define GRID_SETUP() do {} while (0)
#define GRID_SYNC() cg::this_grid().sync()
#else
#define GRID_SETUP() volatile LAS unsigned* xb_st = (volatile LAS unsigned*)(F.lds + MISC_OFF); \
    if (F.tid < 2) xb_st[F.tid] = 0u; __syncthreads(); \
    XcdBarrier xbar; xbar.bar = (unsigned*)A.ws + CW_BAR; xbar.x = 0; xbar.st = xb_st; \
    if (hi - lo > 1) xbar = xcd_barrier_post((unsigned*)A.ws + CW_BAR, xb_st)
#define GRID_SYNC() xcd_barrier(xbar)
#endif

__global__ void __launch_bounds__(NTHREADS, 2) fwd_kernel(Args A) {
    extern __shared__ __attribute__((aligned(16))) unsigned char lds_raw[];
    Frame F;
    F.lds = (LAS unsigned char*)lds_raw;
    F.tid = threadIdx.x; F.lane = F.tid & 63; F.wave = __builtin_amdgcn_readfirstlane(F.tid >> 6);
    F.G = gridDim.x; { const int bx = blockIdx.x; F.vcu = (F.G % 8 == 0) ? (bx % 8) * (F.G / 8) + bx / 8 : bx; }
    const int lo = A.ph_lo, hi = A.ph_hi;
#define IN(k) (lo <= (k) && (k) < hi)
#define SEAM(k) do { if (IN(k) && IN((k) + 1)) { GRID_SYNC(); } } while (0)
    GRID_SETUP();
    if (hi - lo > 1 && F.tid == 0) xb_add((unsigned*)A.ws + CW_XCCTAB + F.vcu, xbar.x + 1u);
    const bool fuse01 = IN(0) && IN(1) && F.G == 256 && PROBE_DUP != 0 && PROBE_DUP != 1;
    if (fuse01) { phase0(F, A, 1.0f, true); SEAM(1); }
    else {
    if (IN(0)) { phase0(F, A, 1.0f, false); if (PROBE_DUP == 0) { __syncthreads(); phase0(F, A, 0.0f, false); } } SEAM(0);
    if (IN(1)) { phase1(F, A); if (PROBE_DUP == 1) { __syncthreads(); phase1(F, A); } } SEAM(1);
    }
    if (IN(2)) {
        {
          pg8::Gemm g{(const bf16_t*)(A.ws + WS_H8), (const bf16_t*)(A.ws + WS_WT8), M, 4096, D / 2}; pg8::StaticOrder S; S.init(M, 4096, F.G, (int)blockIdx.x);
          pg8::EpiIn<true> E{WSB(WS_AB), WSB(WS_U), WSB(WS_Q), WSB(WS_V), WSB(WS_G), (bf16_t*)A.out, (bf16_t*)A.out + (size_t)M * D, WSF(WS_LOGF), WSF(CTL_LB), 0, 1.0f / 64.0f};
          pg8::gemm_phase<pg8::EpiIn<true>, true, true, true>(F.lds, g, S, E); }
        {
          pg8::Gemm g{WSB(WS_H), WSB(WS_WT_IN) + (size_t)4096 * D, M, 7168, D}; pg8::StaticOrder S; S.init(M, 7168, F.G, (int)blockIdx.x);
          pg8::EpiIn<false> E{WSB(WS_AB), WSB(WS_U), WSB(WS_Q), WSB(WS_V), WSB(WS_G), (bf16_t*)A.out, (bf16_t*)A.out + (size_t)M * D, WSF(WS_LOGF), WSF(CTL_LB), 16, 1.0f};
          pg8::gemm_phase<pg8::EpiIn<false>, true, true>(F.lds, g, S, E); }
    } SEAM(2);
    if (IN(3) && IN(4) && F.G == 256 && PROBE_DUP != 3 && PROBE_DUP != 4) { phase3ab_fused(F, A, xbar.x + 1u); SEAM(4); }
    else {
    if (IN(3)) { phase3a(F, A); if (PROBE_DUP == 3) phase3a(F, A); } SEAM(3);
    if (IN(4)) { phase3b(F, A); if (PROBE_DUP == 4) phase3b(F, A); } SEAM(4);
    }
    if (IN(5)) { pg8::Gemm g{WSB(WS_ZO), WSB(WS_WT_M), M, D, D}; pg8::StaticOrder S; S.init(M, D, F.G, (int)blockIdx.x);
        pg8::EpiMerge E{(const bf16_t*)A.out, (const bf16_t*)A.out + (size_t)M * D, WSB(WS_H)};
        pg8::gemm_phase<pg8::EpiMerge, true, true>(F.lds, g, S, E); if (PROBE_DUP == 5) pg8::gemm_phase<pg8::EpiMerge, true, true>(F.lds, g, S, E); } SEAM(5);
    if (IN(6)) { pg8::Gemm g{WSB(WS_H), WSB(WS_WT_O), M, D, D}; pg8::StaticOrder S; S.init(M, D, F.G, (int)blockIdx.x);
        pg8::EpiWo E{A.in[0], WSF(CTL_MOD), A.in[12], WSB(WS_X1), (bf16_t*)A.out, WSF(CTL_RSS1), 1.0f};
        pg8::gemm_phase<pg8::EpiWo, true, true>(F.lds, g, S, E);
        if (PROBE_DUP == 6) { pg8::EpiWo E2 = E; E2.amul = 0.0f; pg8::gemm_phase<pg8::EpiWo, true, true>(F.lds, g, S, E2); } } SEAM(6);
    if (IN(7)) { pg8::Gemm g{(const bf16_t*)A.out, WSB(WS_WT_GU), M, 2 * D_FF, D}; pg8::StaticOrder S; S.init(M, 2 * D_FF, F.G, (int)blockIdx.x);
        pg8::EpiFfn E{WSF(CTL_RSS1), WSF(CTL_BIASGU), WSB(WS_ACT)};
        pg8::gemm_phase<pg8::EpiFfn, true, true>(F.lds, g, S, E); if (PROBE_DUP == 7) pg8::gemm_phase<pg8::EpiFfn, true, true>(F.lds, g, S, E); } SEAM(7);
    const int fuse_norm = (F.G == 256) && (PROBE_DUP != 8);
    if (IN(8)) { pg8::Gemm g{WSB(WS_ACT), WSB(WS_WT_D), M, D, D_FF}; pg8::StaticOrder S; S.init(M, D, F.G, (int)blockIdx.x);
        pg8::EpiDown E{WSB(WS_X1), WSF(CTL_MOD), A.in[16], A.out, WSF(CTL_RSS2), (unsigned*)A.ws + CW_PANEL, 1.0f, fuse_norm};
        pg8::gemm_phase<pg8::EpiDown, true, true>(F.lds, g, S, E);
        if (PROBE_DUP == 8) { pg8::EpiDown E2 = E; E2.amul = 0.0f; pg8::gemm_phase<pg8::EpiDown, true, true>(F.lds, g, S, E2); } }
    if (!fuse_norm) { SEAM(8); if (IN(9)) { phase8(F, A); } }
#undef IN
#undef SEAM
}

constexpr int NPHASES = 10;
extern "C" void kernel_launch(void* const* d_in, const int* in_sizes, int n_in, void* d_out, int out_size, void* d_ws, size_t ws_size, hipStream_t stream) {
    static int grid = 0;
    if (grid == 0) {
        if (n_in != 17 || in_sizes[0] != M * D || out_size != M * D || ws_size < WS_END) { fprintf(stderr, "kernel_launch: unexpected shapes (n_in %d, in0 %d, out %d, ws %zu)\n", n_in, n_in > 0 ? in_sizes[0] : -1, out_size, ws_size); grid = -1; return; }
        int dev = 0, cus = 0, per_cu = 0;
        if (hipGetDevice(&dev) != hipSuccess || hipDeviceGetAttribute(&cus, hipDeviceAttributeMultiprocessorCount, dev) != hipSuccess) { grid = -1; return; }
        if (hipFuncSetAttribute((const void*)fwd_kernel, hipFuncAttributeMaxDynamicSharedMemorySize, LDS_BYTES) != hipSuccess) { fprintf(stderr, "kernel_launch: hipFuncSetAttribute failed\n"); grid = -1; return; }
        if (hipOccupancyMaxActiveBlocksPerMultiprocessor(&per_cu, (const void*)fwd_kernel, NTHREADS, LDS_BYTES) != hipSuccess || per_cu < 1) { fprintf(stderr, "kernel_launch: occupancy query says %d\n", per_cu); (void)hipGetLastError(); grid = -1; return; }
        grid = cus;
    }
    if (grid < 0) return;
    (void)hipMemsetAsync((char*)d_ws + WS_CTL, 0, CTL_BIASGU + (size_t)BATCH * 2 * D_FF * sizeof(float), stream);
    Args a{};
    for (int i = 0; i < 17; ++i) a.in[i] = (const float*)d_in[i];
    a.out = (float*)d_out; a.ws = (unsigned char*)d_ws;
    if (MK_N_LAUNCHES == 1) {
        a.ph_lo = 0; a.ph_hi = NPHASES;
        void* kargs[] = {&a};
        hipError_t e = hipLaunchCooperativeKernel((const void*)fwd_kernel, dim3(grid), dim3(NTHREADS), kargs, LDS_BYTES, stream);
        if (e != hipSuccess) fprintf(stderr, "kernel_launch: cooperative launch failed: %s (grid %d)\n", hipGetErrorString(e), grid);
    } else {
        for (int p = 0; p < NPHASES; ++p) { a.ph_lo = p; a.ph_hi = p + 1; hipLaunchKernelGGL(fwd_kernel, dim3(grid), dim3(NTHREADS), LDS_BYTES, stream, a); }
    }
}
```

Measured before the change: 1.794 ms.

## Quantize gates to u8, store log-forget in bf16, drop duplicate X1 store

Gate sigmoids are now stored as 8-bit fixed-point values and reconstructed in the merge epilogue, and log-forget values are stored as bf16 instead of fp32, which roughly halves or quarters those intermediate buffers. The Wo epilogue writes only the norm-scaled X1, and the down-projection epilogue recovers the unscaled residual by dividing by the clamped FFN scale. The XCC locality table is removed and the fence placement in the barriers is changed. This reduces memory traffic, at the cost of lower precision in the gates, the decay and the residual path.

```diff
diff --git a/kernel.hip b/kernel.hip
--- a/kernel.hip
+++ b/kernel.hip
@@ -32,7 +32,7 @@
 constexpr size_t WS_CTL = 0;
 constexpr size_t CTL_MOD = 65536, CTL_RSS1 = 262144, CTL_RSS2 = 327680, CTL_ZERO_BYTES = 393216;
 constexpr size_t CTL_LB = 393216, CTL_BIASGU = 397312;
-constexpr int CW_BAR = 4096, CW_PANEL = 8192, CW_HEAD = 12288, CW_MODDONE = 14336, CW_XCCTAB = 14400;
+constexpr int CW_BAR = 4096, CW_PANEL = 8192, CW_HEAD = 12288, CW_MODDONE = 14336;
 constexpr size_t WS_WT_IN = 2 * MiB, WS_WT_GU = 46 * MiB, WS_WT_D = 90 * MiB, WS_WT_M = 112 * MiB, WS_WT_O = 120 * MiB;
 constexpr size_t WS_H = 128 * MiB;
 constexpr size_t WS_AB = 192 * MiB, WS_U = 224 * MiB, WS_Q = 256 * MiB, WS_V = 288 * MiB, WS_G = 320 * MiB, WS_LOGF = 352 * MiB, WS_ZO = 416 * MiB;
@@ -218,6 +218,15 @@
 }
 
 typedef f32x4 Acc[2][2][4][2];
+__device__ __forceinline__ f32x4 ffn_scale(const f32x4 gg, const f32x4 sc) { f32x4 r;
+#pragma unroll
+    for (int j = 0; j < 4; ++j) { const float v = gg[j] * (sc[j] + 1.0f); r[j] = __builtin_copysignf(fmaxf(__builtin_fabsf(v), 1e-30f), v); }
+    return r; }
+__device__ __forceinline__ unsigned pack4_u8(float a, float b, float c, float d) {
+    unsigned p = 0; p = __builtin_amdgcn_cvt_pk_u8_f32(a, 0, p); p = __builtin_amdgcn_cvt_pk_u8_f32(b, 1, p); p = __builtin_amdgcn_cvt_pk_u8_f32(c, 2, p); p = __builtin_amdgcn_cvt_pk_u8_f32(d, 3, p); return p; }
+__device__ __forceinline__ void unpack8_u8(const u32x2 w, f32x4& v0, f32x4& v1) {
+    v0[0] = (float)(w.x & 0xffu); v0[1] = (float)((w.x >> 8) & 0xffu); v0[2] = (float)((w.x >> 16) & 0xffu); v0[3] = (float)(w.x >> 24);
+    v1[0] = (float)(w.y & 0xffu); v1[1] = (float)((w.y >> 8) & 0xffu); v1[2] = (float)((w.y >> 16) & 0xffu); v1[3] = (float)(w.y >> 24); }
 __device__ __forceinline__ u32x4 pack8(const f32x4 v0, const f32x4 v1) {
     u32x4 w; w.x = cvt_pk_bf16(v0[0], v0[1]); w.y = cvt_pk_bf16(v0[2], v0[3]); w.z = cvt_pk_bf16(v1[0], v1[1]); w.w = cvt_pk_bf16(v1[2], v1[3]); return w;
 }
@@ -228,7 +237,7 @@
 
 template <bool GATES> struct EpiIn {
     static constexpr bool MIDK = false;
-    bf16_t *AB, *U, *Q, *V, *G, *R, *GB; float* LOGF; const float* lb; int pn_off; float ascale;
+    bf16_t *AB, *U, *Q, *V, *G; unsigned char *R, *GB; bf16_t* LOGF; const float* lb; int pn_off; float ascale;
     __device__ __forceinline__ void mid(Acc&, const Unit&, int, int, int, int) const {}
     __device__ __forceinline__ void operator()(Acc& acc, const Unit& u, int wr, int wc, int fr, int fq) const {
         asm volatile("" : "+v"(fr), "+v"(fq));
@@ -244,10 +253,11 @@
                     for (int n = 0; n < 2; ++n)
 #pragma unroll
                         for (int j = 0; j < 4; ++j) { float a = acc[ai][0][m][n][j] * ascale, b = acc[ai][1][m][n][j] * ascale;
-                            a = fminf(fmaxf(a, -30.f), 30.f); b = fminf(fmaxf(b, -30.f), 30.f);
                             const float ea = 1.0f + fast_exp(-a), eb = 1.0f + fast_exp(-b); const float ia = fast_rcp(ea), ib = fast_rcp(eb);
-                            r[n][j] = eb * ia; gbv[n][j] = ib; }
-                    *(u32x4*)(R + o) = pack8(r[0], r[1]); *(u32x4*)(GB + o) = pack8(gbv[0], gbv[1]); }
+                            r[n][j] = __builtin_rintf(255.0f * ia); gbv[n][j] = fmaxf(__builtin_rintf(255.0f * ib), 1.0f); }
+                    u32x2 wa, wb; wa.x = pack4_u8(r[0][0], r[0][1], r[0][2], r[0][3]); wa.y = pack4_u8(r[1][0], r[1][1], r[1][2], r[1][3]);
+                    wb.x = pack4_u8(gbv[0][0], gbv[0][1], gbv[0][2], gbv[0][3]); wb.y = pack4_u8(gbv[1][0], gbv[1][1], gbv[1][2], gbv[1][3]);
+                    *(u32x2*)(R + o) = wa; *(u32x2*)(GB + o) = wb; }
         } else if (!GATES && pn >= 20 && pn < 28) {
             const int col = 128 * (pn - 20) + cw;
 #pragma unroll
@@ -263,10 +273,10 @@
 #pragma unroll
                 for (int ai = 0; ai < 2; ++ai)
 #pragma unroll
-                    for (int m = 0; m < 4; ++m) { float* o = LOGF + (size_t)(row0 + ai * HALF + m * 16) * HK + col; f32x4 y0, y1;
+                    for (int m = 0; m < 4; ++m) { bf16_t* o = LOGF + (size_t)(row0 + ai * HALF + m * 16) * HK + col; f32x4 y0, y1;
 #pragma unroll
                         for (int j = 0; j < 4; ++j) { y0[j] = fast_log(l0[j] + (1.0f - l0[j]) * sigmoidf_(acc[ai][bj][m][0][j])); y1[j] = fast_log(l1[j] + (1.0f - l1[j]) * sigmoidf_(acc[ai][bj][m][1][j])); }
-                        *(f32x4*)o = y0; *(f32x4*)(o + 4) = y1; } }
+                        *(u32x4*)o = pack8(y0, y1); } }
         } else if (!GATES) {
             bf16_t* dst; int colt; bool act;
             if (pn < 20) { dst = AB; colt = 256 * (pn - 16); act = false; }
@@ -290,29 +300,31 @@
 
 struct EpiMerge {
     static constexpr bool MIDK = true;
-    const bf16_t *R, *GB; bf16_t* MG;
+    const unsigned char *R, *GB; bf16_t* MG;
     __device__ __forceinline__ void mid(Acc& acc, const Unit& u, int wr, int wc, int fr, int fq) const {
         asm volatile("" : "+v"(fr), "+v"(fq));
         const int row0 = u.pm * BM + wr * 64 + fr, col0 = u.pn * BM + wc * 32 + 8 * fq;
 #pragma unroll
         for (int ai = 0; ai < 2; ++ai)
 #pragma unroll
-            for (int m = 0; m < 4; ++m) { const bf16_t* rp = R + (size_t)(row0 + ai * HALF + m * 16) * D + col0;
-#pragma unroll
-                for (int bj = 0; bj < 2; ++bj) { const u32x4 w = *(const u32x4*)(rp + bj * HALF); f32x4 r0, r1; unpack8(w, r0, r1);
-                    acc[ai][bj][m][0] *= r0; acc[ai][bj][m][1] *= r1; } }
+            for (int m = 0; m < 4; ++m) { const size_t o = (size_t)(row0 + ai * HALF + m * 16) * D + col0;
+#pragma unroll
+                for (int bj = 0; bj < 2; ++bj) { const u32x2 wa = *(const u32x2*)(R + o + bj * HALF), wb = *(const u32x2*)(GB + o + bj * HALF);
+                    f32x4 a0, a1, b0, b1; unpack8_u8(wa, a0, a1); unpack8_u8(wb, b0, b1);
+#pragma unroll
+                    for (int j = 0; j < 4; ++j) { acc[ai][bj][m][0][j] *= a0[j] * fast_rcp(b0[j]); acc[ai][bj][m][1][j] *= a1[j] * fast_rcp(b1[j]); } } }
     }
     __device__ __forceinline__ void operator()(Acc& acc, const Unit& u, int wr, int wc, int fr, int fq) const {
         asm volatile("" : "+v"(fr), "+v"(fq));
         const int row0 = u.pm * BM + wr * 64 + fr, col0 = u.pn * BM + wc * 32 + 8 * fq;
-        u32x4 gb[2][2];
-        { const size_t o = (size_t)row0 * D + col0; gb[0][0] = *(const u32x4*)(GB + o); gb[0][1] = *(const u32x4*)(GB + o + HALF); }
+        u32x2 gb[2][2];
+        { const size_t o = (size_t)row0 * D + col0; gb[0][0] = *(const u32x2*)(GB + o); gb[0][1] = *(const u32x2*)(GB + o + HALF); }
 #pragma unroll
         for (int it = 0; it < 8; ++it) { const int ai = it >> 2, m = it & 3; const size_t o = (size_t)(row0 + ai * HALF + m * 16) * D + col0;
-            if (it < 7) { const size_t o2 = (size_t)(row0 + ((it + 1) >> 2) * HALF + ((it + 1) & 3) * 16) * D + col0; gb[(it + 1) & 1][0] = *(const u32x4*)(GB + o2); gb[(it + 1) & 1][1] = *(const u32x4*)(GB + o2 + HALF); }
-#pragma unroll
-            for (int bj = 0; bj < 2; ++bj) { f32x4 g0, g1; unpack8(gb[it & 1][bj], g0, g1);
-                *(u32x4*)(MG + o + bj * HALF) = pack8(acc[ai][bj][m][0] * g0, acc[ai][bj][m][1] * g1); } }
+            if (it < 7) { const size_t o2 = (size_t)(row0 + ((it + 1) >> 2) * HALF + ((it + 1) & 3) * 16) * D + col0; gb[(it + 1) & 1][0] = *(const u32x2*)(GB + o2); gb[(it + 1) & 1][1] = *(const u32x2*)(GB + o2 + HALF); }
+#pragma unroll
+            for (int bj = 0; bj < 2; ++bj) { f32x4 g0, g1; unpack8_u8(gb[it & 1][bj], g0, g1);
+                *(u32x4*)(MG + o + bj * HALF) = pack8(acc[ai][bj][m][0] * (g0 * (1.0f / 255.0f)), acc[ai][bj][m][1] * (g1 * (1.0f / 255.0f))); } }
     }
 };
 
@@ -329,7 +341,7 @@
         for (int bj = 0; bj < 2; ++bj)
 #pragma unroll
             for (int n = 0; n < 2; ++n) { const int c = col0 + bj * HALF + 4 * n; gt[bj][n] = *(const f32x4*)(mb + 2 * D + c);
-                const f32x4 s = *(const f32x4*)(mb + 4 * D + c), gg = *(const f32x4*)(gffn + c); gm[bj][n] = gg * (s + 1.0f); }
+                const f32x4 s = *(const f32x4*)(mb + 4 * D + c), gg = *(const f32x4*)(gffn + c); gm[bj][n] = ffn_scale(gg, s); }
         f32x4 xb[2][4];
         { const size_t o = (size_t)row0 * D + col0;
 #pragma unroll
@@ -344,7 +356,6 @@
 #pragma unroll
                 for (int n = 0; n < 2; ++n) { v[n] = xb[it & 1][bj * 2 + n] + gt[bj][n] * acc[ai][bj][m][n];
                     ss += (v[n][0] * v[n][0] + v[n][1] * v[n][1]) + (v[n][2] * v[n][2] + v[n][3] * v[n][3]); }
-                *(u32x4*)(X1 + o + bj * HALF) = pack8(v[0], v[1]);
                 *(u32x4*)(X1S + o + bj * HALF) = pack8(v[0] * gm[bj][0], v[1] * gm[bj][1]); }
             ss += __shfl_xor(ss, 16); ss += __shfl_xor(ss, 32);
             if (fq == 0) atomicAdd(rss + row, ss * amul); }
@@ -381,17 +392,20 @@
 
 struct EpiDown {
     static constexpr bool MIDK = false;
-    const bf16_t* X1; const float* mod; const float* gfin; float* out; float* rss; unsigned* cnt; float amul; int fused;
+    const bf16_t* X1; const float* mod; const float* gfin; float* out; float* rss; unsigned* cnt; float amul; int fused; const float* gffn;
     __device__ __forceinline__ void mid(Acc&, const Unit&, int, int, int, int) const {}
     __device__ __forceinline__ void operator()(Acc& acc, const Unit& u, int wr, int wc, int fr, int fq) const {
         asm volatile("" : "+v"(fr), "+v"(fq));
         const int row0 = u.pm * BM + wr * 64 + fr, col0 = u.pn * BM + wc * 32 + 8 * fq; const int b = u.pm >> 4;
         const float* mb = mod + (size_t)b * NMOD + 5 * D;
-        { f32x4 gt[2][2];
+        { f32x4 gt[2][2], rs[2][2];
 #pragma unroll
           for (int bj = 0; bj < 2; ++bj)
 #pragma unroll
-            for (int n = 0; n < 2; ++n) gt[bj][n] = *(const f32x4*)(mb + col0 + bj * HALF + 4 * n);
+            for (int n = 0; n < 2; ++n) { const int c = col0 + bj * HALF + 4 * n; gt[bj][n] = *(const f32x4*)(mb + c);
+                const f32x4 sv = ffn_scale(*(const f32x4*)(gffn + c), *(const f32x4*)(mb - D + c));
+#pragma unroll
+                for (int j = 0; j < 4; ++j) rs[bj][n][j] = fast_rcp(sv[j]); }
           u32x4 xb[2][2];
           { const size_t o = (size_t)row0 * D + col0; xb[0][0] = *(const u32x4*)(X1 + o); xb[0][1] = *(const u32x4*)(X1 + o + HALF); }
 #pragma unroll
@@ -403,7 +417,7 @@
 #pragma unroll
                 for (int bj = 0; bj < 2; ++bj) { f32x4 xv[2]; unpack8(xb[it & 1][bj], xv[0], xv[1]);
 #pragma unroll
-                    for (int n = 0; n < 2; ++n) { const f32x4 v = xv[n] + gt[bj][n] * acc[ai][bj][m][n];
+                    for (int n = 0; n < 2; ++n) { const f32x4 v = xv[n] * rs[bj][n] + gt[bj][n] * acc[ai][bj][m][n];
                         acc[ai][bj][m][n] = v; ss += (v[0] * v[0] + v[1] * v[1]) + (v[2] * v[2] + v[3] * v[3]); } }
                 ss += __shfl_xor(ss, 16); ss += __shfl_xor(ss, 32);
                 if (fq == 0) atomicAdd(rss + row, ss * amul); } }
@@ -551,8 +565,9 @@
     const LAS f32x4* shf = (const LAS f32x4*)(F.lds);
     if (fused) { __syncthreads();
         if (F.tid == 0) { unsigned* cw = (unsigned*)A.ws + CW_MODDONE; unsigned sp = 0;
+            __builtin_amdgcn_fence(__ATOMIC_ACQUIRE, "agent");
             while (__hip_atomic_load(cw, __ATOMIC_RELAXED, __HIP_MEMORY_SCOPE_AGENT) < (unsigned)F.G) { __builtin_amdgcn_s_sleep(2); if (++sp > (1u << 22)) break; }
-            __builtin_amdgcn_fence(__ATOMIC_ACQUIRE, "agent"); asm volatile("s_waitcnt vmcnt(0)" ::: "memory"); }
+            asm volatile("s_waitcnt vmcnt(0)" ::: "memory"); }
         __syncthreads();
         for (int i = F.tid; i < D; i += NTHREADS) { f32x4 v; v[0] = MOD[0 * (size_t)NMOD + 3 * D + i]; v[1] = MOD[1 * (size_t)NMOD + 3 * D + i]; v[2] = MOD[2 * (size_t)NMOD + 3 * D + i]; v[3] = MOD[3 * (size_t)NMOD + 3 * D + i];
             ((LAS f32x4*)(F.lds))[i] = v; }
@@ -617,12 +632,12 @@
 
 constexpr int RS = 272, RS_V = 272;
 constexpr int SC_RAWSZ = 21632, SC_RAWL = 17408, SC_AIMG = 3 * SC_RAWSZ, SC_DEC = SC_AIMG + 2 * 2304;
-struct ScanRegs { u32x4 v0, v1; f32x4 lf; };
-__device__ __forceinline__ void scan_load(ScanRegs& R, const bf16_t* vg, const float* lg, int chunk, int tid) {
+struct ScanRegs { u32x4 v0, v1; u32x2 lf; };
+__device__ __forceinline__ void scan_load(ScanRegs& R, const bf16_t* vg, const bf16_t* lg, int chunk, int tid) {
     const size_t r0 = (size_t)chunk * CHUNK;
     R.v0 = *(const u32x4*)(vg + (r0 + (tid >> 4)) * HV + (tid & 15) * 8);
     R.v1 = *(const u32x4*)(vg + (r0 + 32 + (tid >> 4)) * HV + (tid & 15) * 8);
-    if (tid < 256) R.lf = *(const f32x4*)(lg + (r0 + (tid >> 2)) * HK + (tid & 3) * 4);
+    if (tid < 256) R.lf = *(const u32x2*)(lg + (r0 + (tid >> 2)) * HK + (tid & 3) * 4);
 }
 __device__ __forceinline__ void scan_write(const ScanRegs& R, LAS unsigned char* L, int slot, int tid) {
     LAS unsigned char* base = L + slot * SC_RAWSZ;
@@ -630,7 +645,7 @@
     *(LAS u32x4*)(base + (32 + (tid >> 4)) * RS_V + (tid & 15) * 16) = R.v1;
     if (tid < 256) { const int t = tid >> 2, cq = tid & 3;
 #pragma unroll
-        for (int i = 0; i < 4; ++i) *(LAS float*)(base + SC_RAWL + (4 * cq + i) * 264 + 4 * t) = R.lf[i]; }
+        for (int i = 0; i < 4; ++i) { const unsigned wv = (i < 2) ? R.lf.x : R.lf.y; *(LAS float*)(base + SC_RAWL + (4 * cq + i) * 264 + 4 * t) = __uint_as_float((i & 1) ? (wv & 0xffff0000u) : (wv << 16)); } }
 }
 #define DPP_SHR(x, n) __int_as_float(__builtin_amdgcn_update_dpp(0, __float_as_int(x), 0x110 | (n), 0xf, 0xf, true))
 __device__ __forceinline__ f32x2 scan_aread(LAS unsigned char* L, int slot, int w, int lane) {
@@ -649,15 +664,15 @@
     *(LAS unsigned*)(L + SC_AIMG + p * 2304 + c * 144 + 4 * tt) = cvt_pk_bf16(k0, k1);
     if (tt == 31) *(LAS float*)(L + SC_DEC + p * 64 + 4 * c) = fast_exp(blast);
 }
-__device__ __forceinline__ void scan_item(Frame& F, const float* LOGF, const bf16_t* V, bf16_t* SST, int item) {
+__device__ __forceinline__ void scan_item(Frame& F, const bf16_t* LOGF, const bf16_t* V, bf16_t* SST, int item) {
     const int b = item >> 6, h = (item >> 3) & 7, ks = item & 7;
     const int tid = F.tid, lane = F.lane, w = F.wave, l15 = lane & 15, g = lane >> 4;
     LAS unsigned char* L = F.lds;
-    const float* lg = LOGF + (size_t)(b * SEQ) * HK + h * 128 + ks * 16;
+    const bf16_t* lg = LOGF + (size_t)(b * SEQ) * HK + h * 128 + ks * 16;
     const bf16_t* vg = V + (size_t)(b * SEQ) * HV + h * 128;
     bf16_t* sp = SST + ((size_t)((b * NH + h) * NCHUNK) * 128 + 16 * w + l15) * 128 + ks * 16 + 4 * g;
     ScanRegs R0, R1, R2, R3, R4, R5;
-    R0.lf = (f32x4){0.f, 0.f, 0.f, 0.f}; R1.lf = R0.lf; R2.lf = R0.lf; R3.lf = R0.lf; R4.lf = R0.lf; R5.lf = R0.lf;
+    R0.lf = (u32x2){0u, 0u}; R1.lf = R0.lf; R2.lf = R0.lf; R3.lf = R0.lf; R4.lf = R0.lf; R5.lf = R0.lf;
     scan_load(R4, vg, lg, 0, tid); scan_load(R5, vg, lg, 1, tid);
     scan_load(R0, vg, lg, 2, tid); scan_load(R1, vg, lg, 3, tid); scan_load(R2, vg, lg, 4, tid); scan_load(R3, vg, lg, 5, tid);
     scan_write(R4, L, 0, tid); scan_write(R5, L, 1, tid);
@@ -694,17 +709,17 @@
     __syncthreads();
 }
 __device__ __forceinline__ void phase3a(Frame& F, const Args& A) {
-    for (int it = F.vcu; it < BATCH * NH * 8; it += F.G) scan_item(F, WSF(WS_LOGF), WSB(WS_V), WSB(WS_H), it);
+    for (int it = F.vcu; it < BATCH * NH * 8; it += F.G) scan_item(F, WSB(WS_LOGF), WSB(WS_V), WSB(WS_H), it);
 }
 
 constexpr int L_QT = 0, L_KB = 17408, L_VS = 34816, L_QA = 52224, L_SC = 95744, L_TOT = 104960, L_RR = 107008, L_SSQ = 109056, SCS = 144;
-struct OutPtrs { const float* LOGF; const bf16_t *Q, *V, *GO, *SST; const float* gnorm; bf16_t* ZO; const bf16_t *U, *AB; const float* conv_w; };
+struct OutPtrs { const bf16_t* LOGF; const bf16_t *Q, *V, *GO, *SST; const float* gnorm; bf16_t* ZO; const bf16_t *U, *AB; const float* conv_w; };
 struct OutRegs { f32x2 lf[8]; unsigned qq[8]; u32x4 vv[2]; bf16x8 SA[4]; u32x4 cu0[2], cu1[2], cu2[2], cab[2]; u32x2 go[4]; };
 __device__ __forceinline__ void out_ld1(OutRegs& R, const OutPtrs& P, int item, int tid, int lane, int w) {
     const int b = item >> 9, h = (item >> 6) & 7, n = item & 63; const size_t row0 = (size_t)b * SEQ + (size_t)n * CHUNK;
-    const float* lfp = P.LOGF + (row0 + 8 * w) * HK + h * 128 + 2 * lane; const bf16_t* qp = P.Q + (row0 + 8 * w) * HK + h * 128 + 2 * lane;
-#pragma unroll
-    for (int i = 0; i < 8; ++i) { R.lf[i] = *(const f32x2*)(lfp + (size_t)i * HK); R.qq[i] = *(const unsigned*)(qp + (size_t)i * HK); }
+    const bf16_t* lfp = P.LOGF + (row0 + 8 * w) * HK + h * 128 + 2 * lane; const bf16_t* qp = P.Q + (row0 + 8 * w) * HK + h * 128 + 2 * lane;
+#pragma unroll
+    for (int i = 0; i < 8; ++i) { const unsigned lw = *(const unsigned*)(lfp + (size_t)i * HK); R.lf[i] = (f32x2){__uint_as_float(lw << 16), __uint_as_float(lw & 0xffff0000u)}; R.qq[i] = *(const unsigned*)(qp + (size_t)i * HK); }
 #pragma unroll
     for (int j = 0; j < 2; ++j) { const int id = tid + 512 * j, r = id >> 4, ch = id & 15; R.vv[j] = *(const u32x4*)(P.V + (row0 + r) * HV + h * 128 + ch * 8); }
 }
@@ -730,9 +745,17 @@
     if (count <= 0) return;
     OutRegs R;
     out_ld1(R, P, first, tid, lane, w); out_ldC(R, P, first, tid); out_ldS(R, P, first, lane, w); out_ldG(R, P, first, lane, w);
+    const f32x4 gn = *(const f32x4*)(P.gnorm + 16 * w + 4 * g);
+    int hc = (first >> 6) & 7; f32x4 cw0[2], cw1[2], cw2[2];
+    { const int c8 = hc * 128 + (tid & 15) * 8;
+#pragma unroll
+      for (int qq2 = 0; qq2 < 2; ++qq2) { cw0[qq2] = *(const f32x4*)(P.conv_w + c8 + 4 * qq2); cw1[qq2] = *(const f32x4*)(P.conv_w + DC + c8 + 4 * qq2); cw2[qq2] = *(const f32x4*)(P.conv_w + 2 * DC + c8 + 4 * qq2); } }
     for (int q = 0; q < count; ++q) {
     const int item = first + q * stride, nitem = item + stride; const bool more = (q + 1 < count);
     const int b = item >> 9, h = (item >> 6) & 7, n = item & 63;
+    if (h != hc) { hc = h; const int c8 = h * 128 + (tid & 15) * 8;
+#pragma unroll
+      for (int qq2 = 0; qq2 < 2; ++qq2) { cw0[qq2] = *(const f32x4*)(P.conv_w + c8 + 4 * qq2); cw1[qq2] = *(const f32x4*)(P.conv_w + DC + c8 + 4 * qq2); cw2[qq2] = *(const f32x4*)(P.conv_w + 2 * DC + c8 + 4 * qq2); } }
     const size_t row0 = (size_t)b * SEQ + (size_t)n * CHUNK;
     {
 #pragma unroll
@@ -765,13 +788,11 @@
 #pragma unroll
           for (int j = 0; j < 3; ++j) if (j < tb) *(LAS unsigned*)(L + L_QA + ((tb * (tb + 1) / 2 + j) * 16 + rb + i) * RS + 4 * lane) = cvt_pk_bf16(qe.x * ej[j].x, qe.y * ej[j].y); }
       if (more) out_ld1(R, P, nitem, tid, lane, w);
-      { const int c8 = h * 128 + (tid & 15) * 8; f32x4 w0[2], w1[2], w2[2];
-#pragma unroll
-        for (int qq2 = 0; qq2 < 2; ++qq2) { w0[qq2] = *(const f32x4*)(P.conv_w + c8 + 4 * qq2); w1[qq2] = *(const f32x4*)(P.conv_w + DC + c8 + 4 * qq2); w2[qq2] = *(const f32x4*)(P.conv_w + 2 * DC + c8 + 4 * qq2); }
+      { const int c8 = h * 128 + (tid & 15) * 8;
 #pragma unroll
         for (int j = 0; j < 2; ++j) { const int r = (tid >> 4) + 32 * j;
             f32x4 a0, a1, b0, b1, c0, c1, d0, d1; pg8::unpack8(R.cu0[j], a0, a1); pg8::unpack8(R.cu1[j], b0, b1); pg8::unpack8(R.cu2[j], c0, c1); pg8::unpack8(R.cab[j], d0, d1);
-            const f32x4 z0 = d0 * (w0[0] * a0 + w1[0] * b0 + w2[0] * c0), z1 = d1 * (w0[1] * a1 + w1[1] * b1 + w2[1] * c1);
+            const f32x4 z0 = d0 * (cw0[0] * a0 + cw1[0] * b0 + cw2[0] * c0), z1 = d1 * (cw0[1] * a1 + cw1[1] * b1 + cw2[1] * c1);
             *(u32x4*)(P.ZO + (row0 + r) * D + c8) = pg8::pack8(z0, z1); } }
       if (more) out_ldC(R, P, nitem, tid);
       __syncthreads(); }
@@ -812,40 +833,38 @@
         s += __shfl_xor(s, 16); s += __shfl_xor(s, 32);
         if (g == 0) ((LAS float*)(L + L_SSQ))[(16 * tb + l15) * 8 + w] = s; }
     __syncthreads();
-    const f32x4 gn = *(const f32x4*)(P.gnorm + 16 * w + 4 * g);
+    const u32x2 gcur[4] = {R.go[0], R.go[1], R.go[2], R.go[3]};
+    if (more) out_ldG(R, P, nitem, lane, w);
 #pragma unroll
     for (int tb = 0; tb < 4; ++tb) { const int t = 16 * tb + l15;
         const f32x4 s0 = *(const LAS f32x4*)(L + L_SSQ + t * 32), s1 = *(const LAS f32x4*)(L + L_SSQ + t * 32 + 16);
         const float rstd = rsqrtf(((s0[0] + s0[1]) + (s0[2] + s0[3]) + (s1[0] + s1[1]) + (s1[2] + s1[3])) * (1.0f / 128.0f) + EPS);
-        const u32x2 gv = R.go[tb];
+        const u32x2 gv = gcur[tb];
         const float g0 = __uint_as_float(gv.x << 16), g1 = __uint_as_float(gv.x & 0xffff0000u), g2 = __uint_as_float(gv.y << 16), g3 = __uint_as_float(gv.y & 0xffff0000u);
         u32x2 wv; wv.x = cvt_pk_bf16(o[tb][0] * rstd * gn[0] * g0, o[tb][1] * rstd * gn[1] * g1); wv.y = cvt_pk_bf16(o[tb][2] * rstd * gn[2] * g2, o[tb][3] * rstd * gn[3] * g3);
         *(u32x2*)(P.ZO + (row0 + t) * D + DC + h * 128 + 16 * w + 4 * g) = wv; }
-    if (more) out_ldG(R, P, nitem, lane, w);
-    __syncthreads();
-    }
+    }
+    __syncthreads();
 }
 __device__ __forceinline__ void phase3b(Frame& F, const Args& A) {
-    const OutPtrs P{WSF(WS_LOGF), WSB(WS_Q), WSB(WS_V), WSB(WS_G), WSB(WS_H), A.in[8], WSB(WS_ZO), WSB(WS_U), WSB(WS_AB), A.in[6]};
+    const OutPtrs P{WSB(WS_LOGF), WSB(WS_Q), WSB(WS_V), WSB(WS_G), WSB(WS_H), A.in[8], WSB(WS_ZO), WSB(WS_U), WSB(WS_AB), A.in[6]};
     const int total = BATCH * NH * NCHUNK;
     out_items(F, P, F.vcu, F.vcu < total ? (total - F.vcu + F.G - 1) / F.G : 0, F.G);
 }
-__device__ __forceinline__ void phase3ab_fused(Frame& F, const Args& A, unsigned myx1) {
+__device__ __forceinline__ void phase3ab_fused(Frame& F, const Args& A) {
     const int item = F.vcu;
-    unsigned pv = myx1;
-    if (F.wave == 0 && F.lane < 8) pv = __hip_atomic_load((unsigned*)A.ws + CW_XCCTAB + (item & ~7) + F.lane, __ATOMIC_RELAXED, __HIP_MEMORY_SCOPE_AGENT);
-    scan_item(F, WSF(WS_LOGF), WSB(WS_V), WSB(WS_H), item);
+    scan_item(F, WSB(WS_LOGF), WSB(WS_V), WSB(WS_H), item);
     asm volatile("s_waitcnt vmcnt(0)" ::: "memory");
     __syncthreads();
-    const bool same_xcd = (__ballot(pv != myx1) == 0ull);
     if (F.tid == 0) { unsigned* cw = (unsigned*)A.ws + CW_HEAD + 64 * (item >> 3);
-        if (!same_xcd) { __builtin_amdgcn_fence(__ATOMIC_RELEASE, "agent"); asm volatile("s_waitcnt vmcnt(0)" ::: "memory"); }
+        __builtin_amdgcn_fence(__ATOMIC_RELEASE, "agent"); asm volatile("s_waitcnt vmcnt(0)" ::: "memory");
         __hip_atomic_fetch_add(cw, 1u, __ATOMIC_RELAXED, __HIP_MEMORY_SCOPE_AGENT);
+        __builtin_amdgcn_fence(__ATOMIC_ACQUIRE, "agent");
         unsigned sp = 0;
         while (__hip_atomic_load(cw, __ATOMIC_RELAXED, __HIP_MEMORY_SCOPE_AGENT) < 8u) { __builtin_amdgcn_s_sleep(2); if (++sp > (1u << 22)) break; }
-        __builtin_amdgcn_fence(__ATOMIC_ACQUIRE, "agent"); asm volatile("s_waitcnt vmcnt(0)" ::: "memory"); }
-    __syncthreads();
-    const OutPtrs P{WSF(WS_LOGF), WSB(WS_Q), WSB(WS_V), WSB(WS_G), WSB(WS_H), A.in[8], WSB(WS_ZO), WSB(WS_U), WSB(WS_AB), A.in[6]};
+        asm volatile("s_waitcnt vmcnt(0)" ::: "memory"); }
+    __syncthreads();
+    const OutPtrs P{WSB(WS_LOGF), WSB(WS_Q), WSB(WS_V), WSB(WS_G), WSB(WS_H), A.in[8], WSB(WS_ZO), WSB(WS_U), WSB(WS_AB), A.in[6]};
     const int bh = item >> 3, ks = item & 7;
 #ifdef PROBE_P3X
     for (int rep = 0; rep <= PROBE_P3X; ++rep) { __syncthreads(); out_items(F, P, bh * NCHUNK + ks * 8, 8, 1); }
@@ -913,16 +932,16 @@
         if (old + 1u == (gen + 1u) * nloc) {
             __builtin_amdgcn_fence(__ATOMIC_RELEASE, "agent");
             asm volatile("s_waitcnt vmcnt(0)" ::: "memory");
+            __builtin_amdgcn_fence(__ATOMIC_ACQUIRE, "agent");
             const unsigned og = xb_add(&bar[XB_TOP], 1u);
             const unsigned tg = og / nx;
             if (og + 1u == (tg + 1u) * nx) xb_add(&bar[XB_TOPGEN], 1u);
             else XB_SPIN(xb_ld(&bar[XB_TOPGEN]) == tg, bar);
-            __builtin_amdgcn_fence(__ATOMIC_ACQUIRE, "agent");
             xb_add(&bar[XB_XGEN(b.x)], 1u);
             asm volatile("s_waitcnt vmcnt(0)" ::: "memory");
         } else {
+            __builtin_amdgcn_fence(__ATOMIC_ACQUIRE, "agent");
             XB_SPIN(xb_ld(&bar[XB_XGEN(b.x)]) == gen, bar);
-            __builtin_amdgcn_fence(__ATOMIC_ACQUIRE, "agent");
             asm volatile("s_waitcnt vmcnt(0)" ::: "memory");
         }
     }
@@ -952,7 +971,6 @@
 #define IN(k) (lo <= (k) && (k) < hi)
 #define SEAM(k) do { if (IN(k) && IN((k) + 1)) { GRID_SYNC(); } } while (0)
     GRID_SETUP();
-    if (hi - lo > 1 && F.tid == 0) xb_add((unsigned*)A.ws + CW_XCCTAB + F.vcu, xbar.x + 1u);
     const bool fuse01 = IN(0) && IN(1) && F.G == 256 && PROBE_DUP != 0 && PROBE_DUP != 1;
     if (fuse01) { phase0(F, A, 1.0f, true); SEAM(1); }
     else {
@@ -962,31 +980,31 @@
     if (IN(2)) {
         {
           pg8::Gemm g{(const bf16_t*)(A.ws + WS_H8), (const bf16_t*)(A.ws + WS_WT8), M, 4096, D / 2}; pg8::StaticOrder S; S.init(M, 4096, F.G, (int)blockIdx.x);
-          pg8::EpiIn<true> E{WSB(WS_AB), WSB(WS_U), WSB(WS_Q), WSB(WS_V), WSB(WS_G), (bf16_t*)A.out, (bf16_t*)A.out + (size_t)M * D, WSF(WS_LOGF), WSF(CTL_LB), 0, 1.0f / 64.0f};
+          pg8::EpiIn<true> E{WSB(WS_AB), WSB(WS_U), WSB(WS_Q), WSB(WS_V), WSB(WS_G), (unsigned char*)A.out, (unsigned char*)A.out + (size_t)M * D, WSB(WS_LOGF), WSF(CTL_LB), 0, 1.0f / 64.0f};
           pg8::gemm_phase<pg8::EpiIn<true>, true, true, true>(F.lds, g, S, E); }
         {
           pg8::Gemm g{WSB(WS_H), WSB(WS_WT_IN) + (size_t)4096 * D, M, 7168, D}; pg8::StaticOrder S; S.init(M, 7168, F.G, (int)blockIdx.x);
-          pg8::EpiIn<false> E{WSB(WS_AB), WSB(WS_U), WSB(WS_Q), WSB(WS_V), WSB(WS_G), (bf16_t*)A.out, (bf16_t*)A.out + (size_t)M * D, WSF(WS_LOGF), WSF(CTL_LB), 16, 1.0f};
+          pg8::EpiIn<false> E{WSB(WS_AB), WSB(WS_U), WSB(WS_Q), WSB(WS_V), WSB(WS_G), (unsigned char*)A.out, (unsigned char*)A.out + (size_t)M * D, WSB(WS_LOGF), WSF(CTL_LB), 16, 1.0f};
           pg8::gemm_phase<pg8::EpiIn<false>, true, true>(F.lds, g, S, E); }
     } SEAM(2);
-    if (IN(3) && IN(4) && F.G == 256 && PROBE_DUP != 3 && PROBE_DUP != 4) { phase3ab_fused(F, A, xbar.x + 1u); SEAM(4); }
+    if (IN(3) && IN(4) && F.G == 256 && PROBE_DUP != 3 && PROBE_DUP != 4) { phase3ab_fused(F, A); SEAM(4); }
     else {
     if (IN(3)) { phase3a(F, A); if (PROBE_DUP == 3) phase3a(F, A); } SEAM(3);
     if (IN(4)) { phase3b(F, A); if (PROBE_DUP == 4) phase3b(F, A); } SEAM(4);
     }
     if (IN(5)) { pg8::Gemm g{WSB(WS_ZO), WSB(WS_WT_M), M, D, D}; pg8::StaticOrder S; S.init(M, D, F.G, (int)blockIdx.x);
-        pg8::EpiMerge E{(const bf16_t*)A.out, (const bf16_t*)A.out + (size_t)M * D, WSB(WS_H)};
+        pg8::EpiMerge E{(const unsigned char*)A.out, (const unsigned char*)A.out + (size_t)M * D, WSB(WS_H)};
         pg8::gemm_phase<pg8::EpiMerge, true, true>(F.lds, g, S, E); if (PROBE_DUP == 5) pg8::gemm_phase<pg8::EpiMerge, true, true>(F.lds, g, S, E); } SEAM(5);
     if (IN(6)) { pg8::Gemm g{WSB(WS_H), WSB(WS_WT_O), M, D, D}; pg8::StaticOrder S; S.init(M, D, F.G, (int)blockIdx.x);
-        pg8::EpiWo E{A.in[0], WSF(CTL_MOD), A.in[12], WSB(WS_X1), (bf16_t*)A.out, WSF(CTL_RSS1), 1.0f};
+        pg8::EpiWo E{A.in[0], WSF(CTL_MOD), A.in[12], WSB(WS_X1), WSB(WS_X1), WSF(CTL_RSS1), 1.0f};
         pg8::gemm_phase<pg8::EpiWo, true, true>(F.lds, g, S, E);
         if (PROBE_DUP == 6) { pg8::EpiWo E2 = E; E2.amul = 0.0f; pg8::gemm_phase<pg8::EpiWo, true, true>(F.lds, g, S, E2); } } SEAM(6);
-    if (IN(7)) { pg8::Gemm g{(const bf16_t*)A.out, WSB(WS_WT_GU), M, 2 * D_FF, D}; pg8::StaticOrder S; S.init(M, 2 * D_FF, F.G, (int)blockIdx.x);
+    if (IN(7)) { pg8::Gemm g{WSB(WS_X1), WSB(WS_WT_GU), M, 2 * D_FF, D}; pg8::StaticOrder S; S.init(M, 2 * D_FF, F.G, (int)blockIdx.x);
         pg8::EpiFfn E{WSF(CTL_RSS1), WSF(CTL_BIASGU), WSB(WS_ACT)};
         pg8::gemm_phase<pg8::EpiFfn, true, true>(F.lds, g, S, E); if (PROBE_DUP == 7) pg8::gemm_phase<pg8::EpiFfn, true, true>(F.lds, g, S, E); } SEAM(7);
     const int fuse_norm = (F.G == 256) && (PROBE_DUP != 8);
     if (IN(8)) { pg8::Gemm g{WSB(WS_ACT), WSB(WS_WT_D), M, D, D_FF}; pg8::StaticOrder S; S.init(M, D, F.G, (int)blockIdx.x);
-        pg8::EpiDown E{WSB(WS_X1), WSF(CTL_MOD), A.in[16], A.out, WSF(CTL_RSS2), (unsigned*)A.ws + CW_PANEL, 1.0f, fuse_norm};
+        pg8::EpiDown E{WSB(WS_X1), WSF(CTL_MOD), A.in[16], A.out, WSF(CTL_RSS2), (unsigned*)A.ws + CW_PANEL, 1.0f, fuse_norm, A.in[12]};
         pg8::gemm_phase<pg8::EpiDown, true, true>(F.lds, g, S, E);
         if (PROBE_DUP == 8) { pg8::EpiDown E2 = E; E2.amul = 0.0f; pg8::gemm_phase<pg8::EpiDown, true, true>(F.lds, g, S, E2); } }
     if (!fuse_norm) { SEAM(8); if (IN(9)) { phase8(F, A); } }
```

New measurement: 1.746 ms. 1.03x faster.
